# Optimization experiments

Measured on AMD Instinct MI355X. Metric: run time of the kernel, lower is better.

Reference implementation:

```python
"""Hybrid diffusion / flow-matching backbone block (DEPTH layers) over latent tokens with a context prefix.

Even layers: windowed GQA with per-head sink logits (mixer A) and global QK-RMSNorm GQA with 2-D axial
rotary (mixer B) as parallel head groups sharing one input projection and one output projection.
Odd layers: order-2 Hyena gated long convolution with implicit, exponentially windowed filters (mixer C).
Every layer: adaLN-modulated RMSNorm pre-norm, gated residual, then a squared-ReLU MLP sub-layer.
Context tokens go through the same weights, modulated by c_ctx, and read only context tokens.

Inputs:
  x      (BATCH, SEQ, D_MODEL)      noisy latent tokens, row = t // GRID_W, col = t % GRID_W
  c      (BATCH, D_MODEL)           per-sample conditioning (timestep + pooled condition)
  ctx    (BATCH, CTX_LEN, D_MODEL)  context tokens (un-noised prefix, no positions)
  c_ctx  (D_MODEL,)                 learned modulation vector for context tokens
  stacked per-layer parameters (see setup_inputs)
Output:
  (BATCH, SEQ, D_MODEL) latent stream after the final RMSNorm
"""
import math
import jax
import jax.numpy as jnp
from jax import lax
import numpy as np

D_MODEL = 2048
BATCH = 1
SEQ = 8192
DEPTH = 4

GRID_W = 64
CTX_LEN = 256
HEAD_DIM = 128
A_Q_HEADS = 8
A_KV_HEADS = 2
B_Q_HEADS = 8
B_KV_HEADS = 2
WINDOW = 128
ATTN_BLOCK = 128
ROPE_THETA = 10000.0
AXIS_DIM = HEAD_DIM // 2
Q_WIDTH = (A_Q_HEADS + B_Q_HEADS) * HEAD_DIM
KV_WIDTH = (A_KV_HEADS + B_KV_HEADS) * HEAD_DIM
ATTN_IN_WIDTH = Q_WIDTH + 2 * KV_WIDTH
HYENA_ORDER = 2
HYENA_IN_WIDTH = (HYENA_ORDER + 1) * D_MODEL
SHORT_CONV = 3
FILTER_EMB = 33
FILTER_HIDDEN = 64
DECAY_TARGET = 1e-2
FAST_DECAY_PCT = 0.3
SLOW_DECAY_PCT = 1.5
MAX_DECAY = math.log(DECAY_TARGET) / FAST_DECAY_PCT
MIN_DECAY = math.log(DECAY_TARGET) / SLOW_DECAY_PCT
D_FF = 4 * D_MODEL
N_MOD = 6
N_ATTN_LAYERS = (DEPTH + 1) // 2
N_HYENA_LAYERS = DEPTH // 2
EPS = 1e-6


def rms_norm(x, g):
    x32 = x.astype(jnp.float32)
    y = x32 * lax.rsqrt(jnp.mean(x32 * x32, axis=-1, keepdims=True) + EPS)
    return y.astype(x.dtype) * g


def modulate(h, shift, scale):
    return h * (1 + scale) + shift


def axial_rope_tables(n_tok):
    rows = n_tok // GRID_W
    row = jnp.repeat(jnp.arange(rows, dtype=jnp.float32), GRID_W)
    col = jnp.tile(jnp.arange(GRID_W, dtype=jnp.float32), rows)
    inv = ROPE_THETA ** (-jnp.arange(0, AXIS_DIM, 2, dtype=jnp.float32) / AXIS_DIM)
    ang_r = row[:, None] * inv[None]
    ang_c = col[:, None] * inv[None]
    return (jnp.cos(ang_r), jnp.sin(ang_r), jnp.cos(ang_c), jnp.sin(ang_c))


def _rotate(x, cos, sin):
    x1, x2 = jnp.split(x, 2, axis=-1)
    cos = cos[:, None, :].astype(x.dtype)
    sin = sin[:, None, :].astype(x.dtype)
    return jnp.concatenate([x1 * cos - x2 * sin, x2 * cos + x1 * sin], axis=-1)


def apply_axial_rope(x, rope):
    cos_r, sin_r, cos_c, sin_c = rope
    xr, xc = jnp.split(x, 2, axis=-1)
    return jnp.concatenate([_rotate(xr, cos_r, sin_r), _rotate(xc, cos_c, sin_c)], axis=-1)


def _split_cols(t, sizes):
    idx = [int(v) for v in np.cumsum(sizes)[:-1]]
    return jnp.split(t, idx, axis=-1)


def _heads(t):
    return t.reshape(t.shape[0], t.shape[1], -1, HEAD_DIM)


def _gqa(q, n_kv):
    b, s, hq, dh = q.shape
    return q.reshape(b, s, n_kv, hq // n_kv, dh)


def window_attention(q, k, v, k_ctx, v_ctx, sink):
    '''q (B,S,Hkv,G,dh) scaled and rotated; k,v (B,S,Hkv,dh); k_ctx,v_ctx (B,C,Hkv,dh); sink (Hkv*G,).
    Latent query i reads latent keys j with |i-j| <= WINDOW, all context keys and a sink logit, in one softmax.'''
    b, s, hkv, g, dh = q.shape
    nb = s // ATTN_BLOCK
    nw = -(-WINDOW // ATTN_BLOCK)
    kw_len = (2 * nw + 1) * ATTN_BLOCK
    n_ctx = k_ctx.shape[1]
    qb = q.reshape(b, nb, ATTN_BLOCK, hkv, g, dh)
    pad = ((0, 0), (nw * ATTN_BLOCK, nw * ATTN_BLOCK), (0, 0), (0, 0))
    kp = jnp.pad(k, pad).reshape(b, nb + 2 * nw, ATTN_BLOCK, hkv, dh)
    vp = jnp.pad(v, pad).reshape(b, nb + 2 * nw, ATTN_BLOCK, hkv, dh)
    kw = jnp.concatenate([kp[:, o:o + nb] for o in range(2 * nw + 1)], axis=2)
    vw = jnp.concatenate([vp[:, o:o + nb] for o in range(2 * nw + 1)], axis=2)
    blk = jnp.arange(nb)[:, None] * ATTN_BLOCK
    q_pos = blk + jnp.arange(ATTN_BLOCK)[None]
    k_pos = blk - nw * ATTN_BLOCK + jnp.arange(kw_len)[None]
    valid = (jnp.abs(k_pos[:, None, :] - q_pos[:, :, None]) <= WINDOW) & ((k_pos >= 0) & (k_pos < s))[:, None, :]
    s_loc = jnp.einsum('bnqhgd,bnkhd->bnhgqk', qb, kw).astype(jnp.float32)
    s_loc = jnp.where(valid[None, :, None, None], s_loc, -jnp.inf)
    s_ctx = jnp.einsum('bnqhgd,bchd->bnhgqc', qb, k_ctx).astype(jnp.float32)
    s_sink = jnp.broadcast_to(sink.astype(jnp.float32).reshape(hkv, g)[None, None, :, :, None, None], s_loc.shape[:-1] + (1,))
    p = jax.nn.softmax(jnp.concatenate([s_loc, s_ctx, s_sink], axis=-1), axis=-1).astype(v.dtype)
    o = (jnp.einsum('bnhgqk,bnkhd->bnqhgd', p[..., :kw_len], vw)
         + jnp.einsum('bnhgqc,bchd->bnqhgd', p[..., kw_len:kw_len + n_ctx], v_ctx))
    return o.reshape(b, s, hkv * g, dh)


def global_attention(q, k_all, v_all):
    '''q (B,S,Hkv,G,dh) scaled; k_all,v_all (B,C+S,Hkv,dh): all context keys plus all latent keys.
    Bidirectional softmax attention swept over ATTN_BLOCK-query blocks.'''
    b, s, hkv, g, dh = q.shape
    nb = s // ATTN_BLOCK
    qb = jnp.moveaxis(q.reshape(b, nb, ATTN_BLOCK, hkv, g, dh), 1, 0)

    def one_block(q_blk):
        sc = jnp.einsum('bqhgd,bkhd->bhgqk', q_blk, k_all).astype(jnp.float32)
        p = jax.nn.softmax(sc, axis=-1).astype(v_all.dtype)
        return jnp.einsum('bhgqk,bkhd->bqhgd', p, v_all)

    o = lax.map(one_block, qb)
    return jnp.moveaxis(o, 0, 1).reshape(b, s, hkv * g, dh)


def context_attention(q, k, v, sink=None):
    '''Context queries read only context keys (no positions). q (B,C,Hkv,G,dh) scaled; k,v (B,C,Hkv,dh).'''
    b, n, hkv, g, dh = q.shape
    sc = jnp.einsum('bqhgd,bkhd->bhgqk', q, k).astype(jnp.float32)
    if sink is not None:
        s_sink = jnp.broadcast_to(sink.astype(jnp.float32).reshape(hkv, g)[None, :, :, None, None], sc.shape[:-1] + (1,))
        p = jax.nn.softmax(jnp.concatenate([sc, s_sink], axis=-1), axis=-1)[..., :-1]
    else:
        p = jax.nn.softmax(sc, axis=-1)
    o = jnp.einsum('bhgqk,bkhd->bqhgd', p.astype(v.dtype), v)
    return o.reshape(b, n, hkv * g, dh)


def attention_mixer(h_lat, h_ctx, w_in, w_out, sink, q_norm, k_norm, rope, ctx_out):
    '''Parallel head groups A (windowed GQA + sink) and B (QK-norm global GQA), one input / one output projection.
    Projection columns: [qA | qB | kA | kB | vA | vB].'''
    b, s, _ = h_lat.shape
    n_ctx = h_ctx.shape[1]
    scale = HEAD_DIM ** -0.5
    kv_sizes = [A_KV_HEADS * HEAD_DIM, B_KV_HEADS * HEAD_DIM, A_KV_HEADS * HEAD_DIM, B_KV_HEADS * HEAD_DIM]
    q_sizes = [A_Q_HEADS * HEAD_DIM, B_Q_HEADS * HEAD_DIM]
    qa, qb, ka, kb, va, vb = [_heads(t) for t in _split_cols(h_lat @ w_in, q_sizes + kv_sizes)]
    qb = rms_norm(qb, q_norm)
    kb = rms_norm(kb, k_norm)
    qa, ka, qb, kb = [apply_axial_rope(t, rope) for t in (qa, ka, qb, kb)]
    ka_c, kb_c, va_c, vb_c = [_heads(t) for t in _split_cols(h_ctx @ w_in[:, Q_WIDTH:], kv_sizes)]
    kb_c = rms_norm(kb_c, k_norm)
    o_a = window_attention(_gqa(qa * scale, A_KV_HEADS), ka, va, ka_c, va_c, sink)
    o_b = global_attention(_gqa(qb * scale, B_KV_HEADS),
                           jnp.concatenate([kb_c, kb], axis=1), jnp.concatenate([vb_c, vb], axis=1))
    y_lat = jnp.concatenate([o_a, o_b], axis=2).reshape(b, s, Q_WIDTH) @ w_out
    if not ctx_out:
        return y_lat, None
    qa_c, qb_c = [_heads(t) for t in _split_cols(h_ctx @ w_in[:, :Q_WIDTH], q_sizes)]
    qb_c = rms_norm(qb_c, q_norm)
    o_ac = context_attention(_gqa(qa_c * scale, A_KV_HEADS), ka_c, va_c, sink)
    o_bc = context_attention(_gqa(qb_c * scale, B_KV_HEADS), kb_c, vb_c)
    y_ctx = jnp.concatenate([o_ac, o_bc], axis=2).reshape(b, n_ctx, Q_WIDTH) @ w_out
    return y_lat, y_ctx


def hyena_filters(n_tok, w1, b1, fr1, w2, b2, fr2, w3):
    '''Implicit per-channel filters of length n_tok from positions 0..n_tok-1: (n_tok, HYENA_ORDER, D_MODEL) f32.
    Filter index j acts at offset j - n_tok//2 (centred); decay window on |offset|.'''
    f32 = jnp.float32
    bands = (FILTER_EMB - 1) // 2
    t = jnp.linspace(0.0, 1.0, n_tok, dtype=f32)[:, None]
    w = 2.0 * math.pi * jnp.arange(n_tok, dtype=f32)[:, None] / n_tok
    f = jnp.linspace(1e-4, bands - 1, bands, dtype=f32)[None]
    feats = jnp.concatenate([t, jnp.cos(f * w), -jnp.sin(f * w)], axis=-1)
    hid = jnp.sin(fr1.astype(f32) * (feats @ w1.astype(f32) + b1.astype(f32)))
    hid = jnp.sin(fr2.astype(f32) * (hid @ w2.astype(f32) + b2.astype(f32)))
    h = (hid @ w3.astype(f32)).reshape(n_tok, HYENA_ORDER, D_MODEL)
    offs = jnp.abs(jnp.arange(n_tok) - n_tok // 2).astype(f32) * (2.0 / n_tok)
    deltas = jnp.abs(jnp.linspace(MIN_DECAY, MAX_DECAY, D_MODEL, dtype=f32))
    h = h * jnp.exp(-offs[:, None, None] * deltas[None, None, :])
    return h * lax.rsqrt(jnp.sum(h * h, axis=0, keepdims=True) + EPS)


def centred_long_conv(z, h):
    '''z (B, L, D), h (L, D): y[t] = sum_j h[j] z[t - (j - L//2)], via FFT with zero padding to 2L.'''
    n_tok = z.shape[1]
    n_fft = 2 * n_tok
    zf = jnp.fft.rfft(z.astype(jnp.float32), n=n_fft, axis=1)
    hf = jnp.fft.rfft(h, n=n_fft, axis=0)
    y = jnp.fft.irfft(zf * hf[None], n=n_fft, axis=1)[:, n_tok // 2:n_tok // 2 + n_tok]
    return y.astype(z.dtype)


def centred_short_conv(u, w, b):
    n_tok = u.shape[1]
    half = SHORT_CONV // 2
    up = jnp.pad(u, ((0, 0), (half, half), (0, 0)))
    return sum(up[:, k:k + n_tok] * w[k] for k in range(SHORT_CONV)) + b


def hyena_mixer(h, w_in, b_in, conv_w, conv_b, filt, skip, w_out, b_out):
    '''Order-2 Hyena: z1 = v; z2 = x1 * (h1 * z1 + d1 z1); y = x2 * (h2 * z2 + d2 z2); out projection.'''
    u = centred_short_conv(h @ w_in + b_in, conv_w, conv_b)
    x1, x2, v = jnp.split(u, HYENA_ORDER + 1, axis=-1)
    z = x1 * (centred_long_conv(v, filt[:, 0]) + v * skip[0])
    z = x2 * (centred_long_conv(z, filt[:, 1]) + z * skip[1])
    return z @ w_out + b_out


def sq_relu_mlp(h, w1, w2):
    return jnp.square(jax.nn.relu(h @ w1)) @ w2


def setup_inputs(seed: int = 0) -> dict:
    key = jax.random.key(seed)
    ks = iter(jax.random.split(key, 40))

    def nrm(shape, scale):
        return scale * jax.random.normal(next(ks), shape, jnp.float32)

    D = D_MODEL
    NA = N_ATTN_LAYERS
    NH = N_HYENA_LAYERS
    return {
        'x': nrm((BATCH, SEQ, D), 1.0),
        'c': nrm((BATCH, D), 1.0),
        'ctx': nrm((BATCH, CTX_LEN, D), 1.0),
        'c_ctx': nrm((D,), 1.0),
        'mod_w': nrm((DEPTH, D, N_MOD * D), 0.5 * D ** -0.5),
        'mod_b': nrm((DEPTH, N_MOD * D), 0.01),
        'norm_mix_g': 1.0 + nrm((DEPTH, D), 0.02),
        'norm_mlp_g': 1.0 + nrm((DEPTH, D), 0.02),
        'attn_w_in': nrm((NA, D, ATTN_IN_WIDTH), D ** -0.5),
        'attn_w_out': nrm((NA, Q_WIDTH, D), Q_WIDTH ** -0.5),
        'attn_sink': nrm((NA, A_Q_HEADS), 1.0),
        'attn_q_norm': 1.0 + nrm((NA, HEAD_DIM), 0.02),
        'attn_k_norm': 1.0 + nrm((NA, HEAD_DIM), 0.02),
        'hy_w_in': nrm((NH, D, HYENA_IN_WIDTH), D ** -0.5),
        'hy_b_in': nrm((NH, HYENA_IN_WIDTH), 0.01),
        'hy_conv_w': nrm((NH, SHORT_CONV, HYENA_IN_WIDTH), SHORT_CONV ** -0.5),
        'hy_conv_b': nrm((NH, HYENA_IN_WIDTH), 0.01),
        'hy_f_w1': nrm((NH, FILTER_EMB, FILTER_HIDDEN), FILTER_EMB ** -0.5),
        'hy_f_b1': nrm((NH, FILTER_HIDDEN), 0.1),
        'hy_f_freq1': 1.0 + nrm((NH, FILTER_HIDDEN), 0.02),
        'hy_f_w2': nrm((NH, FILTER_HIDDEN, FILTER_HIDDEN), FILTER_HIDDEN ** -0.5),
        'hy_f_b2': nrm((NH, FILTER_HIDDEN), 0.1),
        'hy_f_freq2': 1.0 + nrm((NH, FILTER_HIDDEN), 0.02),
        'hy_f_w3': nrm((NH, FILTER_HIDDEN, HYENA_ORDER * D), FILTER_HIDDEN ** -0.5),
        'hy_skip': nrm((NH, HYENA_ORDER, D), 0.5),
        'hy_w_out': nrm((NH, D, D), D ** -0.5),
        'hy_b_out': nrm((NH, D), 0.01),
        'mlp_w1': nrm((DEPTH, D, D_FF), D ** -0.5),
        'mlp_w2': nrm((DEPTH, D_FF, D), D_FF ** -0.5),
        'final_g': 1.0 + nrm((D,), 0.02),
    }


def reference(x, c, ctx, c_ctx, mod_w, mod_b, norm_mix_g, norm_mlp_g,
              attn_w_in, attn_w_out, attn_sink, attn_q_norm, attn_k_norm,
              hy_w_in, hy_b_in, hy_conv_w, hy_conv_b, hy_f_w1, hy_f_b1, hy_f_freq1,
              hy_f_w2, hy_f_b2, hy_f_freq2, hy_f_w3, hy_skip, hy_w_out, hy_b_out,
              mlp_w1, mlp_w2, final_g):
    n_lat = x.shape[1]
    n_ctx = ctx.shape[1]
    rope = axial_rope_tables(n_lat)
    last_ctx_layer = 2 * ((DEPTH - 1) // 2)
    c_act = jax.nn.silu(c)
    cc_act = jax.nn.silu(c_ctx)
    ctx_s = ctx
    for i in range(DEPTH):
        j = i // 2
        is_attn = (i % 2 == 0)
        ctx_updated = i < last_ctx_layer
        mod = (c_act @ mod_w[i] + mod_b[i])[:, None, :]
        sh1, sc1, g1, sh2, sc2, g2 = jnp.split(mod, N_MOD, axis=-1)
        h_lat = modulate(rms_norm(x, norm_mix_g[i]), sh1, sc1)
        if is_attn or ctx_updated:
            mod_c = cc_act @ mod_w[i] + mod_b[i]
            csh1, csc1, cg1, csh2, csc2, cg2 = jnp.split(mod_c, N_MOD, axis=-1)
            h_ctx = modulate(rms_norm(ctx_s, norm_mix_g[i]), csh1, csc1)
        if is_attn:
            y_lat, y_ctx = attention_mixer(h_lat, h_ctx, attn_w_in[j], attn_w_out[j], attn_sink[j],
                                           attn_q_norm[j], attn_k_norm[j], rope, ctx_updated)
        else:
            fparams = (hy_f_w1[j], hy_f_b1[j], hy_f_freq1[j], hy_f_w2[j], hy_f_b2[j], hy_f_freq2[j], hy_f_w3[j])
            y_lat = hyena_mixer(h_lat, hy_w_in[j], hy_b_in[j], hy_conv_w[j], hy_conv_b[j],
                                hyena_filters(n_lat, *fparams), hy_skip[j], hy_w_out[j], hy_b_out[j])
            if ctx_updated:
                y_ctx = hyena_mixer(h_ctx, hy_w_in[j], hy_b_in[j], hy_conv_w[j], hy_conv_b[j],
                                    hyena_filters(n_ctx, *fparams), hy_skip[j], hy_w_out[j], hy_b_out[j])
        x = x + g1 * y_lat
        x = x + g2 * sq_relu_mlp(modulate(rms_norm(x, norm_mlp_g[i]), sh2, sc2), mlp_w1[i], mlp_w2[i])
        if ctx_updated:
            ctx_s = ctx_s + cg1 * y_ctx
            ctx_s = ctx_s + cg2 * sq_relu_mlp(modulate(rms_norm(ctx_s, norm_mlp_g[i]), csh2, csc2), mlp_w1[i], mlp_w2[i])
    return rms_norm(x, final_g)
```

## Files before the change

### kernel.hip

```cpp
#include <hip/hip_runtime.h>
#include <cstdio>
#include <cstdint>
#define MK_ONE_LAUNCH 1
namespace pg8 {
#define PG8_LAS __attribute__((address_space(3)))
typedef unsigned short bf16_t;
typedef short bf16x8 __attribute__((ext_vector_type(8)));
typedef float f32x4 __attribute__((ext_vector_type(4)));
typedef unsigned u32x4 __attribute__((ext_vector_type(4)));
constexpr int BM = 256, BK = 64, HALF = 128, HTB = HALF * BK * 2  , STAGE_BYTES = 8 * HTB, NXCD = 8, WGM = 8;

__host__ __device__ __forceinline__ int lds_byte(int r, int c) { const int st = (r >> 4) * 2 + (c >> 5), rr = r & 15, cc = c & 31, ob = rr * 64 + cc * 2; return st * 1024 + (ob ^ (((ob >> 9) & 1) << 5)); }
__host__ __device__ __forceinline__ void stage_rc(int b, int& R, int& C) { const int st = b / 1024, sb = b % 1024, swz = sb ^ (((sb >> 9) & 1) << 5); R = (st >> 1) * 16 + swz / 64; C = (st & 1) * 32 + (swz % 64) / 2; }
__host__ __device__ __forceinline__ int perm32(int rho) { const int n = rho >> 4, i = rho & 15; return 8 * (i >> 2) + 4 * n + (i & 3); }

struct Unit { int pm, pn; };
struct Gemm { const bf16_t* A; const bf16_t* Bt; int M, N, K; };

struct StaticOrder {
    int nM, nN, nwg, G, c;
    __host__ __device__ void init(int M, int N, int G_, int c_) { nM = M / BM; nN = N / BM; nwg = nM * nN; G = G_; c = c_; }
    __host__ __device__ bool next(int i, Unit& u) const {
        const long L = (long)i * G + c; if (L >= nwg) return false;
        int wgid = (int)L; { const int q = nwg / NXCD, r = nwg % NXCD, xcd = wgid % NXCD, off = wgid / NXCD; wgid = (xcd < r ? xcd * (q + 1) : r * (q + 1) + (xcd - r) * q) + off; }
        const int nig = WGM * nN, gid = wgid / nig, fm = gid * WGM, gsz = (nM - fm) < WGM ? (nM - fm) : WGM;
        u.pm = fm + ((wgid % nig) % gsz); u.pn = (wgid % nig) / gsz; return true;
    }
    __device__ __forceinline__ void a_ready(const Unit&) const {}
    __device__ __forceinline__ void done(const Unit&) const {}
};

__device__ __forceinline__ unsigned cvt_pk_bf16(float lo, float hi) { unsigned r; asm volatile("v_cvt_pk_bf16_f32 %0, %1, %2" : "=v"(r) : "v"(lo), "v"(hi)); return r; }

template <int ACT> struct EpiBf16 {
    static constexpr bool PERM = true, AFTER_DRAIN = false;
    bf16_t* O; int ldc; const float* bias;
    __device__ __forceinline__ void operator()(const f32x4 (&acc)[2][2][4][2], const Unit& u, int wr, int wc, int fr, int fq) const {
        const int row0 = u.pm * BM + wr * 64 + fr; const int col0 = u.pn * BM + wc * 32 + 8 * fq;
        f32x4 bv[2][2];
#pragma unroll
        for (int bj = 0; bj < 2; ++bj)
#pragma unroll
            for (int n = 0; n < 2; ++n) bv[bj][n] = bias ? *(const f32x4*)(bias + col0 + bj * HALF + 4 * n) : (f32x4){0.f, 0.f, 0.f, 0.f};
#pragma unroll
        for (int ai = 0; ai < 2; ++ai)
#pragma unroll
            for (int m = 0; m < 4; ++m) { bf16_t* rowp = O + (size_t)(row0 + ai * HALF + m * 16) * ldc + col0;
#pragma unroll
                for (int bj = 0; bj < 2; ++bj) { f32x4 v0 = acc[ai][bj][m][0] + bv[bj][0], v1 = acc[ai][bj][m][1] + bv[bj][1];
                    if (ACT == 1) {
#pragma unroll
                        for (int j = 0; j < 4; ++j) { const float a = fmaxf(v0[j], 0.f), b = fmaxf(v1[j], 0.f); v0[j] = a * a; v1[j] = b * b; } }
                    u32x4 w; w.x = cvt_pk_bf16(v0[0], v0[1]); w.y = cvt_pk_bf16(v0[2], v0[3]); w.z = cvt_pk_bf16(v1[0], v1[1]); w.w = cvt_pk_bf16(v1[2], v1[3]);
                    *(u32x4*)(rowp + bj * HALF) = w; } }
    }
};
struct EpiResGate {
    static constexpr bool PERM = false, AFTER_DRAIN = false;
    float* X; int ldc; const float* bias; const float* gate_lat; const float* gate_ctx; int ctx_pm;
    __device__ __forceinline__ void operator()(const f32x4 (&acc)[2][2][4][2], const Unit& u, int wr, int wc, int fr, int fq) const {
        const int row0 = u.pm * BM + wr * 64 + fr, col0 = u.pn * BM + wc * 32 + 4 * fq;
        const float* gate = (u.pm >= ctx_pm) ? gate_ctx : gate_lat;
        f32x4 bv[2][2], gv[2][2];
#pragma unroll
        for (int bj = 0; bj < 2; ++bj)
#pragma unroll
            for (int n = 0; n < 2; ++n) { bv[bj][n] = bias ? *(const f32x4*)(bias + col0 + bj * HALF + n * 16) : (f32x4){0.f, 0.f, 0.f, 0.f};
                gv[bj][n] = *(const f32x4*)(gate + col0 + bj * HALF + n * 16); }
#pragma unroll
        for (int ai = 0; ai < 2; ++ai)
#pragma unroll
            for (int m = 0; m < 4; ++m) { float* rowp = X + (size_t)(row0 + ai * HALF + m * 16) * ldc + col0;
#pragma unroll
                for (int bj = 0; bj < 2; ++bj)
#pragma unroll
                    for (int n = 0; n < 2; ++n) { f32x4* p = (f32x4*)(rowp + bj * HALF + n * 16); const f32x4 old = *p; *p = old + gv[bj][n] * (acc[ai][bj][m][n] + bv[bj][n]); } }
    }
};

template <class Epi, class Sched, bool ALIGN_EPI = false, bool SP2 = false>
__device__ __forceinline__ void gemm_phase(PG8_LAS unsigned char* lds, const Gemm g, const Sched& S, const Epi& E, const int tid) {
    const int wid = __builtin_amdgcn_readfirstlane(tid >> 6), lane = tid & 63, wr = wid >> 2, wc = wid & 3, fr = lane & 15, fq = lane >> 4;
    const int K = g.K, nt = K / BK;
    unsigned voffA[2], voffB[2];
#pragma unroll
    for (int i = 0; i < 2; ++i) { int R, C; stage_rc(tid * 16 + i * 8192, R, C); const int Rb = Epi::PERM ? ((R & ~31) + perm32(R & 31)) : R;
        voffA[i] = (unsigned)(R * K + C) * 2u; voffB[i] = (unsigned)(Rb * K + C) * 2u; }
    const size_t kstep = (size_t)(BK * 2);
    const size_t hstep = (size_t)HALF * K * 2;
    const size_t tstep = 2 * hstep;
    const unsigned ldsw = (unsigned)wid * 1024u;
    const int aoff = lds_byte(wr * 64 + fr, fq * 8), boff = lds_byte(wc * 32 + fr, fq * 8);
#define PG8_SA(b, h) (((b) * 2 + (h)) * HTB)
#define PG8_SB(b, h) ((4 + (b) * 2 + (h)) * HTB)
#define PG8_STAGE(bufoff, gbase, voff) do { _Pragma("unroll") for (int _i = 0; _i < 2; ++_i) \
        __builtin_amdgcn_global_load_lds((const unsigned*)((const char*)(gbase) + (voff)[_i]), (PG8_LAS unsigned*)(lds + (bufoff) + ldsw + _i * 8192), 16, 0, 0); } while (0)
#define PG8_LDA(dst, b, h) do { _Pragma("unroll") for (int m = 0; m < 4; ++m) _Pragma("unroll") for (int k = 0; k < 2; ++k) dst[m][k] = *(const PG8_LAS bf16x8*)(lds + PG8_SA(b, h) + aoff + m * 2048 + k * 1024); } while (0)
#define PG8_LDB(dst, b, h) do { _Pragma("unroll") for (int n = 0; n < 2; ++n) _Pragma("unroll") for (int k = 0; k < 2; ++k) dst[n][k] = *(const PG8_LAS bf16x8*)(lds + PG8_SB(b, h) + boff + n * 2048 + k * 1024); } while (0)
#define PG8_MMA(ai, bj, At, Bt) do { __builtin_amdgcn_s_setprio(1); _Pragma("unroll") for (int m = 0; m < 4; ++m) _Pragma("unroll") for (int n = 0; n < 2; ++n) _Pragma("unroll") for (int k = 0; k < 2; ++k) \
        acc[ai][bj][m][n] = __builtin_amdgcn_mfma_f32_16x16x32_bf16(Bt[n][k], At[m][k], acc[ai][bj][m][n], 0, 0, 0); __builtin_amdgcn_s_setprio(0); } while (0)
#define PG8_WAIT_V(n) asm volatile("s_waitcnt vmcnt(" #n ")" ::: "memory")
#define PG8_WAIT_L(n) asm volatile("s_waitcnt lgkmcnt(" #n ")" ::: "memory")
#define PG8_BAR __builtin_amdgcn_s_barrier()
#define PG8_SCHED __builtin_amdgcn_sched_barrier(0)
    Unit cur, nxt; int ui = 0;
    if (!S.next(0, cur)) return;
    f32x4 acc[2][2][4][2];
#pragma unroll
    for (int a = 0; a < 2; ++a)
#pragma unroll
        for (int b = 0; b < 2; ++b)
#pragma unroll
            for (int m = 0; m < 4; ++m)
#pragma unroll
                for (int n = 0; n < 2; ++n) acc[a][b][m][n] = (f32x4){0.f, 0.f, 0.f, 0.f};
    bf16x8 At[4][2], B0[2][2], B1[2][2];
    const char* cA = (const char*)g.A + (size_t)cur.pm * tstep; const char* cB = (const char*)g.Bt + (size_t)cur.pn * tstep;
    S.a_ready(cur);
    if constexpr (SP2) {
        PG8_STAGE(PG8_SB(0, 0), cB, voffB); PG8_STAGE(PG8_SB(0, 1), cB + hstep, voffB); PG8_STAGE(PG8_SA(0, 0), cA, voffA); PG8_STAGE(PG8_SA(0, 1), cA + hstep, voffA);
        if (wr == 1) PG8_BAR;
        PG8_WAIT_V(2); PG8_BAR;
        PG8_STAGE(PG8_SB(1, 0), cB + kstep, voffB); PG8_STAGE(PG8_SA(1, 0), cA + kstep, voffA); PG8_STAGE(PG8_SB(1, 1), cB + hstep + kstep, voffB);
        PG8_WAIT_V(6); PG8_BAR;
    } else {
        PG8_STAGE(PG8_SB(0, 0), cB, voffB); PG8_STAGE(PG8_SA(0, 0), cA, voffA); PG8_STAGE(PG8_SB(0, 1), cB + hstep, voffB); PG8_STAGE(PG8_SA(0, 1), cA + hstep, voffA);
        if (wr == 1) PG8_BAR;
        PG8_WAIT_V(4); PG8_BAR;
        PG8_STAGE(PG8_SB(1, 0), cB + kstep, voffB); PG8_STAGE(PG8_SA(1, 0), cA + kstep, voffA); PG8_STAGE(PG8_SB(1, 1), cB + hstep + kstep, voffB);
        PG8_WAIT_V(6); PG8_BAR;
    }
    for (;;) {
        const bool has_next = S.next(ui + 1, nxt);
        const char* nA = has_next ? (const char*)g.A + (size_t)nxt.pm * tstep : cA; const char* nB = has_next ? (const char*)g.Bt + (size_t)nxt.pn * tstep : cB;
        for (int t = 0; t < nt; t += 2) {
            const bool last = (t == nt - 2);
            const char* a1 = cA + (size_t)(t + 1) * kstep;
            const char* a2 = last ? nA : cA + (size_t)(t + 2) * kstep; const char* b2 = last ? nB : cB + (size_t)(t + 2) * kstep;
            const char* a3 = a2 + kstep; const char* b3 = b2 + kstep;
            if (last && has_next) S.a_ready(nxt);
            if constexpr (SP2) {
            PG8_LDB(B0, 0, 0); PG8_LDB(B1, 0, 1); PG8_SCHED; PG8_LDA(At, 0, 0); PG8_STAGE(PG8_SA(1, 1), a1 + hstep, voffA);
            PG8_WAIT_V(8); PG8_WAIT_L(0); PG8_BAR; PG8_MMA(0, 0, At, B0); PG8_MMA(0, 1, At, B1); PG8_BAR; PG8_SCHED;
            PG8_LDA(At, 0, 1); PG8_STAGE(PG8_SB(0, 0), b2, voffB); PG8_STAGE(PG8_SB(0, 1), b2 + hstep, voffB); PG8_STAGE(PG8_SA(0, 0), a2, voffA);
            PG8_WAIT_V(8); PG8_WAIT_L(0); PG8_BAR; PG8_MMA(1, 0, At, B0); PG8_MMA(1, 1, At, B1); PG8_BAR; PG8_SCHED;
            PG8_LDB(B0, 1, 0); PG8_LDB(B1, 1, 1); PG8_SCHED; PG8_LDA(At, 1, 0); PG8_STAGE(PG8_SA(0, 1), a2 + hstep, voffA);
            PG8_WAIT_V(8); PG8_WAIT_L(0); PG8_BAR; PG8_MMA(0, 0, At, B0); PG8_MMA(0, 1, At, B1); PG8_BAR; PG8_SCHED;
            PG8_LDA(At, 1, 1); PG8_STAGE(PG8_SB(1, 0), b3, voffB); PG8_STAGE(PG8_SB(1, 1), b3 + hstep, voffB); PG8_STAGE(PG8_SA(1, 0), a3, voffA);
            PG8_WAIT_V(8); PG8_WAIT_L(0); PG8_BAR; PG8_MMA(1, 0, At, B0); PG8_MMA(1, 1, At, B1); PG8_BAR; PG8_SCHED;
            } else {
            PG8_LDB(B0, 0, 0); PG8_SCHED; PG8_LDA(At, 0, 0); PG8_STAGE(PG8_SA(1, 1), a1 + hstep, voffA);
            PG8_WAIT_L(8); PG8_BAR; PG8_WAIT_L(0); PG8_MMA(0, 0, At, B0); PG8_BAR; PG8_SCHED;
            PG8_LDB(B1, 0, 1); PG8_STAGE(PG8_SB(0, 0), b2, voffB);
            PG8_BAR; PG8_WAIT_L(0); PG8_MMA(0, 1, At, B1); PG8_BAR;
            PG8_LDA(At, 0, 1); PG8_STAGE(PG8_SA(0, 0), a2, voffA);
            PG8_BAR; PG8_WAIT_L(0); PG8_MMA(1, 0, At, B0); PG8_BAR; PG8_SCHED;
            PG8_STAGE(PG8_SB(0, 1), b2 + hstep, voffB);
            PG8_WAIT_V(6); PG8_BAR; PG8_MMA(1, 1, At, B1); PG8_BAR;
            PG8_LDB(B0, 1, 0); PG8_SCHED; PG8_LDA(At, 1, 0); PG8_STAGE(PG8_SA(0, 1), a2 + hstep, voffA);
            PG8_WAIT_L(8); PG8_BAR; PG8_WAIT_L(0); PG8_MMA(0, 0, At, B0); PG8_BAR; PG8_SCHED;
            PG8_LDB(B1, 1, 1); PG8_STAGE(PG8_SB(1, 0), b3, voffB);
            PG8_BAR; PG8_WAIT_L(0); PG8_MMA(0, 1, At, B1); PG8_BAR;
            PG8_LDA(At, 1, 1); PG8_STAGE(PG8_SA(1, 0), a3, voffA);
            PG8_BAR; PG8_WAIT_L(0); PG8_MMA(1, 0, At, B0); PG8_BAR; PG8_SCHED;
            PG8_STAGE(PG8_SB(1, 1), b3 + hstep, voffB);
            PG8_WAIT_V(6); PG8_BAR; PG8_MMA(1, 1, At, B1); PG8_BAR;
            }
        }
        if constexpr (ALIGN_EPI) { if (wr == 0) PG8_BAR; }
        if constexpr (!Epi::AFTER_DRAIN) { E(acc, cur, wr, wc, fr, fq); S.done(cur); }
        if (!has_next) break;
#pragma unroll
        for (int a = 0; a < 2; ++a)
#pragma unroll
            for (int b = 0; b < 2; ++b)
#pragma unroll
                for (int m = 0; m < 4; ++m)
#pragma unroll
                    for (int n = 0; n < 2; ++n) acc[a][b][m][n] = (f32x4){0.f, 0.f, 0.f, 0.f};
        cur = nxt; cA = nA; cB = nB; ++ui;
        if constexpr (ALIGN_EPI) { if (wr == 1) PG8_BAR; }
    }
    PG8_WAIT_V(0);
    if constexpr (!ALIGN_EPI) { if (wr == 0) PG8_BAR; }
    PG8_BAR;
    if constexpr (Epi::AFTER_DRAIN) { E.fused(acc, cur, wr, wc, fr, fq, lds, wid, lane); S.done(cur); }
#undef PG8_SA
#undef PG8_SB
#undef PG8_STAGE
#undef PG8_LDA
#undef PG8_LDB
#undef PG8_MMA
#undef PG8_WAIT_V
#undef PG8_WAIT_L
#undef PG8_BAR
#undef PG8_SCHED
}
}
#ifndef PG8_SP2
#define PG8_SP2 true
#endif
#ifndef PG8_ALIGN
#define PG8_ALIGN true
#endif
#ifndef MK_ONE_LAUNCH
#define MK_ONE_LAUNCH 0
#endif

constexpr int D = 2048, S = 8192, C = 256, R = S + C, DEPTH = 4, HD = 128;
constexpr int AW = 3072, HW = 6144, FF = 8192, NMODW = 6 * D;
constexpr float EPS = 1e-6f;
constexpr float QSCALE = 0.08838834764831845f;
constexpr float MIN_DECAY = -3.0701134573253944f, MAX_DECAY = -15.350567286626973f;
constexpr int NWAVES = 8, NTHREADS = 512;

constexpr size_t MiB = 1u << 20;
constexpr size_t WS_CTL = 0, CTL_ZERO_BYTES = 1 * MiB;
constexpr size_t WS_WAIN = 1 * MiB;
constexpr size_t WS_WAOUT = WS_WAIN + 24 * MiB;
constexpr size_t WS_WHIN = WS_WAOUT + 16 * MiB;
constexpr size_t WS_WHOUT = WS_WHIN + 48 * MiB;
constexpr size_t WS_WM1 = WS_WHOUT + 16 * MiB;
constexpr size_t WS_WM2 = WS_WM1 + 128 * MiB;
constexpr size_t WS_X = WS_WM2 + 128 * MiB;
constexpr size_t WS_H = WS_X + 66 * MiB;
constexpr size_t WS_QKV = WS_H + 33 * MiB;
constexpr size_t WS_KP = WS_QKV + 50 * MiB;
constexpr size_t WS_VP = WS_KP + 9 * MiB;
constexpr size_t WS_O = WS_VP + 9 * MiB;
constexpr size_t WS_U = WS_O + 33 * MiB;
constexpr size_t WS_UP = WS_U + 132 * MiB;
constexpr size_t WS_XV = WS_UP + 99 * MiB;
constexpr size_t WS_ZC = WS_XV + 99 * MiB;
constexpr size_t WS_FILT = WS_ZC + 33 * MiB;
constexpr size_t WS_FILTC = WS_FILT + 256 * MiB;
constexpr size_t WS_HID = WS_FILTC + 4 * MiB;
constexpr size_t WS_MISC = WS_HID + 5 * MiB;
constexpr size_t WS_END = WS_MISC + 2 * MiB;
constexpr int MO_MOD = 0, MO_MODC = MO_MOD + 4 * NMODW, MO_RCOS = MO_MODC + 4 * NMODW, MO_RSIN = MO_RCOS + 128 * 32, MO_FPART = MO_RSIN + 128 * 32, MO_FPARTC = MO_FPART + 2 * 4096 * 16, MO_END = MO_FPARTC + 4096;
static_assert((size_t)MO_END * 4 <= 2 * MiB, "misc");
constexpr int CW_BAR = 4096;

constexpr int LDS_BYTES = 147456;
constexpr int MISC_OFF = LDS_BYTES - 256;

#define GAS __attribute__((address_space(1)))
#define LAS __attribute__((address_space(3)))
typedef unsigned short bf16;
typedef unsigned v4u __attribute__((ext_vector_type(4)));
typedef unsigned v2u __attribute__((ext_vector_type(2)));
typedef float f32x4 __attribute__((ext_vector_type(4)));
#define LDS_WAIT() asm volatile("s_waitcnt lgkmcnt(0)" ::: "memory")
__device__ __forceinline__ unsigned f2bf(float f) { unsigned u = __builtin_bit_cast(unsigned, f); return (u + 0x7fffu + ((u >> 16) & 1u)) >> 16; }
__device__ __forceinline__ unsigned pk2(float lo, float hi) { return f2bf(lo) | (f2bf(hi) << 16); }
__device__ __forceinline__ float bf2f(unsigned b) { return __builtin_bit_cast(float, b << 16); }
__device__ __forceinline__ float xl_dpp_b1(float v) { return __builtin_bit_cast(float, __builtin_amdgcn_update_dpp(0, __builtin_bit_cast(int, v), 0xB1, 0xF, 0xF, true)); }
__device__ __forceinline__ float xl_dpp_4e(float v) { return __builtin_bit_cast(float, __builtin_amdgcn_update_dpp(0, __builtin_bit_cast(int, v), 0x4E, 0xF, 0xF, true)); }
__device__ __forceinline__ float xl_swz4(float v)  { return __builtin_bit_cast(float, __builtin_amdgcn_ds_swizzle(__builtin_bit_cast(int, v), 0x101F)); }
__device__ __forceinline__ float xl_swz8(float v)  { return __builtin_bit_cast(float, __builtin_amdgcn_ds_swizzle(__builtin_bit_cast(int, v), 0x201F)); }
__device__ __forceinline__ float xl_swz16(float v) { return __builtin_bit_cast(float, __builtin_amdgcn_ds_swizzle(__builtin_bit_cast(int, v), 0x401F)); }
__device__ __forceinline__ float xl_x32(float v) { const unsigned u = __builtin_bit_cast(unsigned, v); auto rr = __builtin_amdgcn_permlane32_swap(u, u, false, false);
    return __builtin_bit_cast(float, (unsigned)((threadIdx.x & 32) ? rr[0] : rr[1])); }
__device__ __forceinline__ float wave_sum(float v) {
    v += xl_dpp_b1(v); v += xl_dpp_4e(v); v += xl_swz4(v); v += xl_swz8(v); v += xl_swz16(v);
    { const unsigned u = __builtin_bit_cast(unsigned, v); auto rr = __builtin_amdgcn_permlane32_swap(u, u, false, false); v = __builtin_bit_cast(float, (unsigned)rr[0]) + __builtin_bit_cast(float, (unsigned)rr[1]); }
    return v;
}
__device__ __forceinline__ float wave_max(float v) {
    v = fmaxf(v, xl_dpp_b1(v)); v = fmaxf(v, xl_dpp_4e(v)); v = fmaxf(v, xl_swz4(v)); v = fmaxf(v, xl_swz8(v)); v = fmaxf(v, xl_swz16(v));
    { const unsigned u = __builtin_bit_cast(unsigned, v); auto rr = __builtin_amdgcn_permlane32_swap(u, u, false, false); v = fmaxf(__builtin_bit_cast(float, (unsigned)rr[0]), __builtin_bit_cast(float, (unsigned)rr[1])); }
    return v;
}
#define XB_SPIN_CAP_OVERRIDE 1
#define XB_TMO      128
#define XB_XCNT(j)  (256  + 64 * (j))
#define XB_XSUB(j)  (1280 + 64 * (j))
#define XB_XGEN(j)  (2304 + 64 * (j))
#define XB_TOP      3328
#define XB_TOPGEN   3392
#define XCD_BAR_WORDS 3456
#define XB_SPIN_CAP (1u << 22)

__device__ __forceinline__ unsigned xb_ld(unsigned* p)              { return __hip_atomic_load(p, __ATOMIC_RELAXED, __HIP_MEMORY_SCOPE_AGENT); }
__device__ __forceinline__ unsigned xb_add(unsigned* p, unsigned v) { return __hip_atomic_fetch_add(p, v, __ATOMIC_RELAXED, __HIP_MEMORY_SCOPE_AGENT); }
__device__ __forceinline__ unsigned xb_xcc_id() { return (unsigned)__builtin_amdgcn_s_getreg((3 << 11) | 20) & 0xFu; }
#define XB_SPIN(cond, bar) do { unsigned _sp = 0; while (cond) { __builtin_amdgcn_s_sleep(1); \
    if ((++_sp & 255u) == 0u) { if (xb_ld(&(bar)[XB_TMO])) break; if (_sp > XB_SPIN_CAP) { atomicAdd(&(bar)[XB_TMO], 1u); break; } } } } while (0)

struct XcdBarrier {
    unsigned* bar; unsigned x;
    volatile LAS unsigned* st;
};

__device__ __forceinline__ XcdBarrier xcd_barrier_post(unsigned* bar, volatile LAS unsigned* st) {
    XcdBarrier b; b.bar = bar; b.x = xb_xcc_id(); b.st = st;
    if (threadIdx.x == 0) (void)xb_add(&bar[XB_XCNT(b.x)], 1u);
    return b;
}
__device__ __forceinline__ void xcd_barrier_complete(unsigned* bar, unsigned x, unsigned& nloc, unsigned& nx) {
    const unsigned G = gridDim.x * gridDim.y * gridDim.z;
    unsigned sum, cnt, mine, sp = 0u;
    for (;;) {
        sum = 0u; cnt = 0u; mine = 0u;
#pragma unroll
        for (unsigned j = 0; j < 16; ++j) { const unsigned c = xb_ld(&bar[XB_XCNT(j)]); sum += c; cnt += (c > 0u) ? 1u : 0u; mine = (j == x) ? c : mine; }
        if (sum == G) break;
        __builtin_amdgcn_s_sleep(1);
        if ((++sp & 255u) == 0u) { if (xb_ld(&bar[XB_TMO])) break; if (sp > XB_SPIN_CAP) { atomicAdd(&bar[XB_TMO], 1u); break; } }
    }
    nloc = mine > 0u ? mine : 1u; nx = cnt > 0u ? cnt : 1u;
}

__device__ __forceinline__ void xcd_barrier(const XcdBarrier& b) {
    asm volatile("s_waitcnt vmcnt(0)" ::: "memory");
    __syncthreads();
    if (threadIdx.x == 0) {
        unsigned* bar = b.bar;
        __builtin_amdgcn_s_waitcnt(0);
        unsigned nloc = b.st[0], nx = b.st[1];
        if (nloc == 0u) { xcd_barrier_complete(bar, b.x, nloc, nx); b.st[0] = nloc; b.st[1] = nx; }
        const unsigned old = xb_add(&bar[XB_XSUB(b.x)], 1u);
        const unsigned gen = old / nloc;
        if (old + 1u == (gen + 1u) * nloc) {
            __builtin_amdgcn_fence(__ATOMIC_RELEASE, "agent");
            asm volatile("s_waitcnt vmcnt(0)" ::: "memory");
            const unsigned og = xb_add(&bar[XB_TOP], 1u);
            const unsigned tg = og / nx;
            if (og + 1u == (tg + 1u) * nx) xb_add(&bar[XB_TOPGEN], 1u);
            else XB_SPIN(xb_ld(&bar[XB_TOPGEN]) == tg, bar);
            __builtin_amdgcn_fence(__ATOMIC_ACQUIRE, "agent");
            xb_add(&bar[XB_XGEN(b.x)], 1u);
            asm volatile("s_waitcnt vmcnt(0)" ::: "memory");
        } else {
            XB_SPIN(xb_ld(&bar[XB_XGEN(b.x)]) == gen, bar);
            __builtin_amdgcn_fence(__ATOMIC_ACQUIRE, "agent");
            asm volatile("s_waitcnt vmcnt(0)" ::: "memory");
        }
    }
    __syncthreads();
}

__device__ __forceinline__ void p0_transpose_item(const float* W, int K, int N, bf16* WT, LAS float* scr, int item, int lane) {
    const int nblk = N / 32, kb = item / nblk, nb = item % nblk, k0 = 64 * kb, n0 = 32 * nb;
#pragma unroll 8
    for (int i = 0; i < 32; ++i) { const int kk = 2 * i + (lane >> 5); scr[kk * 33 + (lane & 31)] = W[(size_t)(k0 + kk) * N + n0 + (lane & 31)]; }
    LDS_WAIT();
    const int c = lane & 7;
#pragma unroll
    for (int j = 0; j < 4; ++j) { const int n = (lane >> 3) + 8 * j; const LAS float* s = scr + (8 * c) * 33 + n;
        v4u o; o.x = pk2(s[0 * 33], s[1 * 33]); o.y = pk2(s[2 * 33], s[3 * 33]); o.z = pk2(s[4 * 33], s[5 * 33]); o.w = pk2(s[6 * 33], s[7 * 33]);
        *(v4u*)(WT + (size_t)(n0 + n) * K + k0 + 8 * c) = o; }
    LDS_WAIT();
}
__device__ __forceinline__ void transpose_mat(const float* W, int K, int N, bf16* WT, LAS float* scr, int gw, int NGW, int lane) {
    const int items = (K / 64) * (N / 32);
    for (int it = gw; it < items; it += NGW) p0_transpose_item(W, K, N, WT, scr, it, lane);
}

struct Ctx {
    LAS unsigned char* lds; int tid, lane, wave, bid, G, gw, NGW;
};

__device__ __forceinline__ void phase_prologue(const Ctx& F, const float* const* in, unsigned char* ws) {
    float* misc = (float*)(ws + WS_MISC);
    LAS float* scr = (LAS float*)(F.lds + F.wave * 16384);
    for (int j = 0; j < 2; ++j) {
        transpose_mat(in[8] + (size_t)j * D * AW, D, AW, (bf16*)(ws + WS_WAIN) + (size_t)j * AW * D, scr, F.gw, F.NGW, F.lane);
        transpose_mat(in[9] + (size_t)j * D * D, D, D, (bf16*)(ws + WS_WAOUT) + (size_t)j * D * D, scr, F.gw, F.NGW, F.lane);
        transpose_mat(in[13] + (size_t)j * D * HW, D, HW, (bf16*)(ws + WS_WHIN) + (size_t)j * HW * D, scr, F.gw, F.NGW, F.lane);
        transpose_mat(in[25] + (size_t)j * D * D, D, D, (bf16*)(ws + WS_WHOUT) + (size_t)j * D * D, scr, F.gw, F.NGW, F.lane);
    }
    for (int i = 0; i < 4; ++i) {
        transpose_mat(in[27] + (size_t)i * D * FF, D, FF, (bf16*)(ws + WS_WM1) + (size_t)i * FF * D, scr, F.gw, F.NGW, F.lane);
        transpose_mat(in[28] + (size_t)i * FF * D, FF, D, (bf16*)(ws + WS_WM2) + (size_t)i * D * FF, scr, F.gw, F.NGW, F.lane);
    }
    {
        f32x4* X4 = (f32x4*)(ws + WS_X); const f32x4* x4 = (const f32x4*)in[0]; const f32x4* c4 = (const f32x4*)in[2];
        const int gt = F.bid * NTHREADS + F.tid, NGT = F.G * NTHREADS;
        for (int i = gt; i < S * D / 4; i += NGT) X4[i] = x4[i];
        for (int i = gt; i < C * D / 4; i += NGT) X4[S * D / 4 + i] = c4[i];
        for (int i = gt; i < 128 * 32; i += NGT) { const int pos = i >> 5, k = i & 31; const float inv = powf(10000.0f, -(float)(2 * k) / 64.0f); const float a = (float)pos * inv;
            misc[MO_RCOS + i] = cosf(a); misc[MO_RSIN + i] = sinf(a); }
    }
    {
        float* HID = (float*)(ws + WS_HID);
        for (int p = F.gw; p < 2 * S + C; p += F.NGW) {
            int j, i, n; if (p < 2 * S) { j = p >> 13; i = p & (S - 1); n = S; } else { j = 0; i = p - 2 * S; n = C; }
            const float tt = (float)i / (float)(n - 1);
            const float w = (6.283185307179586f * (float)i) / (float)n;
            const int k = (F.lane - 1) & 15; const float fk = 1e-4f + (float)k * ((15.0f - 1e-4f) / 15.0f);
            const float feat = F.lane == 0 ? tt : (F.lane <= 16 ? cosf(fk * w) : (F.lane <= 32 ? -sinf(fk * w) : 0.f));
            const float* w1 = in[17] + (size_t)j * 33 * 64; const float* w2 = in[20] + (size_t)j * 64 * 64;
            float a = in[18][j * 64 + F.lane];
            for (int f = 0; f < 33; ++f) a += __builtin_bit_cast(float, __builtin_amdgcn_readlane(__builtin_bit_cast(int, feat), f)) * w1[f * 64 + F.lane];
            const float h1 = sinf(in[19][j * 64 + F.lane] * a);
            float b = in[21][j * 64 + F.lane];
            for (int q = 0; q < 64; ++q) b += __builtin_bit_cast(float, __builtin_amdgcn_readlane(__builtin_bit_cast(int, h1), q)) * w2[q * 64 + F.lane];
            HID[(size_t)p * 64 + F.lane] = sinf(in[22][j * 64 + F.lane] * b);
        }
    }
    __syncthreads();
    {
        LAS float* s_c = (LAS float*)F.lds; LAS float* s_cc = s_c + D; LAS f32x4* red = (LAS f32x4*)(F.lds + 16384);
        for (int k = F.tid; k < D; k += NTHREADS) { const float a = in[1][k], b = in[3][k]; s_c[k] = a / (1.0f + expf(-a)); s_cc[k] = b / (1.0f + expf(-b)); }
        __syncthreads();
        for (int item = F.bid; item < 4 * 48; item += F.G) {
            const int layer = item / 48, chunk = item % 48, col4 = chunk * 64 + F.lane;
            const f32x4* Wp = (const f32x4*)(in[4] + (size_t)layer * D * NMODW) + col4;
            f32x4 a0 = {0.f, 0.f, 0.f, 0.f}, a1 = {0.f, 0.f, 0.f, 0.f};
#pragma unroll 8
            for (int k = F.wave; k < D; k += 8) { const f32x4 w = Wp[(size_t)k * (NMODW / 4)]; a0 += w * s_c[k]; a1 += w * s_cc[k]; }
            red[(F.wave * 2 + 0) * 64 + F.lane] = a0; red[(F.wave * 2 + 1) * 64 + F.lane] = a1;
            __syncthreads();
            if (F.wave < 2) { f32x4 s = {0.f, 0.f, 0.f, 0.f};
#pragma unroll
                for (int w = 0; w < 8; ++w) s += red[(w * 2 + F.wave) * 64 + F.lane];
                s += ((const f32x4*)(in[5] + (size_t)layer * NMODW))[col4];
                ((f32x4*)(misc + (F.wave ? MO_MODC : MO_MOD) + layer * NMODW))[col4] = s; }
            __syncthreads();
        }
    }
}

__device__ __forceinline__ void phase_filters(const Ctx& F, const float* const* in, unsigned char* ws) {
    float* misc = (float*)(ws + WS_MISC); const float* HID = (const float*)(ws + WS_HID);
    LAS float* red = (LAS float*)F.lds;
    {
        bf16* rg = (bf16*)(ws + WS_FILT);
        for (int q = F.bid * NTHREADS + F.tid; q < 2 * 4096 * 128; q += F.G * NTHREADS) { const int row = q >> 7, e = q & 127; rg[(size_t)row * 8320 + (e < 65 ? e : 8192 + e)] = 0; }
    }
    for (int item = F.bid; item < 2048 + 64; item += F.G) {
        const bool isctx = item >= 2048; int j, g, it, n;
        if (!isctx) { j = item >> 10; g = (item >> 4) & 63; it = item & 15; n = S; } else { j = 0; g = item - 2048; it = 0; n = C; }
        const int i = it * 512 + F.wave * 64 + F.lane; const bool act = i < n;
        const f32x4* hp = (const f32x4*)(HID + ((size_t)(isctx ? 2 * S : j * S) + (act ? i : 0)) * 64);
        float hr[64];
#pragma unroll
        for (int k = 0; k < 16; ++k) { const f32x4 t = hp[k]; hr[4 * k] = t.x; hr[4 * k + 1] = t.y; hr[4 * k + 2] = t.z; hr[4 * k + 3] = t.w; }
        const float offs = fabsf((float)(i - n / 2)) * (2.0f / (float)n);
        float* dstc = (float*)(ws + WS_FILTC); bf16* dstr = (bf16*)(ws + WS_FILT) + (size_t)j * 4096 * 8320;
        for (int o = 0; o < 64; ++o) {
            const int od = g * 64 + o; const float* w3p = in[23] + (size_t)j * 64 * 4096 + od;
            float a = 0.f;
#pragma unroll
            for (int k = 0; k < 64; ++k) a += hr[k] * w3p[(size_t)k * 4096];
            const int d = od & (D - 1); const float delta = fabsf(MIN_DECAY + (float)d * ((MAX_DECAY - MIN_DECAY) / (float)(D - 1)));
            const float h = a * expf(-offs * delta);
            if (act) { if (isctx) dstc[(size_t)od * C + i] = h; else dstr[(size_t)od * 8320 + 8256 - i] = (bf16)f2bf(h); }
            const float ss = wave_sum(act ? h * h : 0.f);
            if (F.lane == 0) red[F.wave * 64 + o] = ss;
        }
        __syncthreads();
        if (F.tid < 64) { float s = 0.f;
#pragma unroll
            for (int w = 0; w < 8; ++w) s += red[w * 64 + F.tid];
            const int od = g * 64 + F.tid;
            if (isctx) misc[MO_FPARTC + od] = s; else misc[MO_FPART + (j * 4096 + od) * 16 + it] = s; }
        __syncthreads();
    }
}

__device__ __forceinline__ void phase_norm_mod(const Ctx& F, const float* X, bf16* H, int nrows, const float* g, const float* shL, const float* scL, const float* shC, const float* scC) {
    for (int r = F.gw; r < nrows; r += F.NGW) {
        const f32x4* xr = (const f32x4*)(X + (size_t)r * D) + F.lane;
        const f32x4* sh = (const f32x4*)(r < S ? shL : shC) + F.lane; const f32x4* sc = (const f32x4*)(r < S ? scL : scC) + F.lane; const f32x4* g4 = (const f32x4*)g + F.lane;
        f32x4 v[8]; float ss = 0.f;
#pragma unroll
        for (int j = 0; j < 8; ++j) { v[j] = xr[64 * j]; ss += (v[j].x * v[j].x + v[j].y * v[j].y) + (v[j].z * v[j].z + v[j].w * v[j].w); }
        const float rstd = 1.0f / sqrtf(wave_sum(ss) * (1.0f / D) + EPS);
        v2u* o = (v2u*)(H + (size_t)r * D) + F.lane;
#pragma unroll
        for (int j = 0; j < 8; ++j) { const f32x4 y = (v[j] * rstd) * g4[64 * j]; const f32x4 z = y * (1.0f + sc[64 * j]) + sh[64 * j];
            v2u w; w.x = pk2(z.x, z.y); w.y = pk2(z.z, z.w); o[64 * j] = w; }
    }
}
__device__ __forceinline__ void phase_final_norm(const Ctx& F, const float* X, float* out, const float* g) {
    for (int r = F.gw; r < S; r += F.NGW) {
        const f32x4* xr = (const f32x4*)(X + (size_t)r * D) + F.lane; const f32x4* g4 = (const f32x4*)g + F.lane;
        f32x4 v[8]; float ss = 0.f;
#pragma unroll
        for (int j = 0; j < 8; ++j) { v[j] = xr[64 * j]; ss += (v[j].x * v[j].x + v[j].y * v[j].y) + (v[j].z * v[j].z + v[j].w * v[j].w); }
        const float rstd = 1.0f / sqrtf(wave_sum(ss) * (1.0f / D) + EPS);
        f32x4* o = (f32x4*)(out + (size_t)r * D) + F.lane;
#pragma unroll
        for (int j = 0; j < 8; ++j) o[64 * j] = (v[j] * rstd) * g4[64 * j];
    }
}

__device__ __forceinline__ void phase_kprep(const Ctx& F, const bf16* QKV, bf16* KP, bf16* VP, const float* knorm, const float* rcos, const float* rsin) {
    const int p = F.lane & 31, half = F.lane >> 5, da = half * 64 + p, db = da + 32;
    for (int r = F.gw; r < R; r += F.NGW) {
        const bool lat = r < S; const int kr = lat ? C + r : r - S;
        const int pos = half == 0 ? (r >> 6) : (r & 63);
        const float cs = lat ? rcos[pos * 32 + p] : 1.0f, sn = lat ? rsin[pos * 32 + p] : 0.0f;
#pragma unroll
        for (int h = 0; h < 4; ++h) {
            const bf16* src = QKV + (size_t)r * AW + 2048 + h * HD;
            float a = bf2f(src[da]), b = bf2f(src[db]);
            if (h >= 2) { const float ss = wave_sum(a * a + b * b); const float rstd = 1.0f / sqrtf(ss * (1.0f / HD) + EPS); a = a * rstd * knorm[da]; b = b * rstd * knorm[db]; }
            const float oa = a * cs - b * sn, ob = b * cs + a * sn;
            bf16* dst = KP + (size_t)kr * 512 + h * HD; dst[da] = (bf16)f2bf(oa); dst[db] = (bf16)f2bf(ob);
            ((unsigned*)(VP + (size_t)kr * 512 + h * HD))[F.lane] = ((const unsigned*)(QKV + (size_t)r * AW + 2560 + h * HD))[F.lane];
        }
    }
}

__device__ __forceinline__ void phase_attn_naive(const Ctx& F, const bf16* QKV, const bf16* KP, const bf16* VP, bf16* O, int nq, const float* sink, const float* qnorm, const float* rcos, const float* rsin) {
    LAS float* qs = (LAS float*)(F.lds + F.wave * 1024); LAS float* outs = qs + 128;
    const int p = F.lane & 31, half = F.lane >> 5, da = half * 64 + p, db = da + 32;
    const int ks = F.lane & 31, dh = F.lane >> 5;
    for (int it = F.gw; it < nq * 16; it += F.NGW) {
        const int r = it >> 4, h = it & 15; const bool lat = r < S;
        {
            const bf16* src = QKV + (size_t)r * AW + h * HD;
            float a = bf2f(src[da]), b = bf2f(src[db]);
            if (h >= 8) { const float ss = wave_sum(a * a + b * b); const float rstd = 1.0f / sqrtf(ss * (1.0f / HD) + EPS); a = a * rstd * qnorm[da]; b = b * rstd * qnorm[db]; }
            const int pos = half == 0 ? (r >> 6) : (r & 63);
            const float cs = lat ? rcos[pos * 32 + p] : 1.0f, sn = lat ? rsin[pos * 32 + p] : 0.0f;
            qs[da] = (a * cs - b * sn) * QSCALE; qs[db] = (b * cs + a * sn) * QSCALE;
            LDS_WAIT();
        }
        const int kvh = h < 8 ? (h >> 2) : 2 + ((h - 8) >> 2);
        int lo = 0, nl = 0;
        if (lat) { if (h < 8) { lo = r - 128 < 0 ? 0 : r - 128; const int hi = r + 128 > S - 1 ? S - 1 : r + 128; nl = hi - lo + 1; } else { lo = 0; nl = S; } }
        const int total = C + nl;
        float m = -1e30f, l = 0.f; float o[64];
#pragma unroll
        for (int d = 0; d < 64; ++d) o[d] = 0.f;
        if (h < 8 && ks == 0) { m = sink[h]; l = 1.0f; }
        const int nsteps = (total + 31) >> 5;
        for (int st = 0; st < nsteps; ++st) {
            const int kk = st * 32 + ks; const bool valid = kk < total; const int kc = valid ? kk : 0;
            const int krow = kc < C ? kc : C + lo + (kc - C);
            const v4u* kp = (const v4u*)(KP + (size_t)krow * 512 + kvh * HD + dh * 64); const v4u* vp = (const v4u*)(VP + (size_t)krow * 512 + kvh * HD + dh * 64);
            float s = 0.f;
#pragma unroll
            for (int c = 0; c < 8; ++c) { const v4u kv = kp[c]; const LAS f32x4* q4 = (const LAS f32x4*)(qs + dh * 64) + 2 * c; const f32x4 qa = q4[0], qb = q4[1];
                s += bf2f(kv.x & 0xffffu) * qa.x + bf2f(kv.x >> 16) * qa.y + bf2f(kv.y & 0xffffu) * qa.z + bf2f(kv.y >> 16) * qa.w
                   + bf2f(kv.z & 0xffffu) * qb.x + bf2f(kv.z >> 16) * qb.y + bf2f(kv.w & 0xffffu) * qb.z + bf2f(kv.w >> 16) * qb.w; }
            s += xl_x32(s);
            if (valid) {
                const float mn = fmaxf(m, s), al = expf(m - mn), pp = expf(s - mn); l = l * al + pp; m = mn;
#pragma unroll
                for (int c = 0; c < 8; ++c) { const v4u vv = vp[c];
                    o[8 * c + 0] = o[8 * c + 0] * al + pp * bf2f(vv.x & 0xffffu); o[8 * c + 1] = o[8 * c + 1] * al + pp * bf2f(vv.x >> 16);
                    o[8 * c + 2] = o[8 * c + 2] * al + pp * bf2f(vv.y & 0xffffu); o[8 * c + 3] = o[8 * c + 3] * al + pp * bf2f(vv.y >> 16);
                    o[8 * c + 4] = o[8 * c + 4] * al + pp * bf2f(vv.z & 0xffffu); o[8 * c + 5] = o[8 * c + 5] * al + pp * bf2f(vv.z >> 16);
                    o[8 * c + 6] = o[8 * c + 6] * al + pp * bf2f(vv.w & 0xffffu); o[8 * c + 7] = o[8 * c + 7] * al + pp * bf2f(vv.w >> 16); }
            }
        }
        const float M = wave_max(m), f = expf(m - M); const float L = 0.5f * wave_sum(l * f); const float rl = 1.0f / L;
#pragma unroll
        for (int d = 0; d < 64; ++d) { float sd = o[d] * f;
            sd += xl_dpp_b1(sd); sd += xl_dpp_4e(sd); sd += xl_swz4(sd); sd += xl_swz8(sd); sd += xl_swz16(sd);
            if (ks == 0) outs[dh * 64 + d] = sd * rl; }
        LDS_WAIT();
        ((unsigned*)(O + (size_t)r * D + h * HD))[F.lane] = pk2(outs[2 * F.lane], outs[2 * F.lane + 1]);
        LDS_WAIT();
    }
}

__device__ __forceinline__ void phase_shortconv(const Ctx& F, const bf16* UP, bf16* XV, const float* cw, const float* cb, int nrows) {
    LAS float* scr = (LAS float*)(F.lds + F.wave * 16896);
    const int ntb = nrows / 64;
    for (int it = F.gw; it < ntb * 96; it += F.NGW) {
        const int tb = it / 96, cbk = it % 96, r0 = tb * 64, c0 = cbk * 64;
        const int slo = tb < 128 ? 0 : S, shi = tb < 128 ? S : R;
        const int c = c0 + F.lane; const float w0 = cw[c], w1 = cw[HW + c], w2 = cw[2 * HW + c], bb = cb[c];
        float prev = (r0 - 1 >= slo) ? bf2f(UP[(size_t)(r0 - 1) * HW + c]) : 0.f; float cur = bf2f(UP[(size_t)r0 * HW + c]);
        for (int t = 0; t < 64; ++t) { const int r = r0 + t; const float nxt = (r + 1 < shi) ? bf2f(UP[(size_t)(r + 1) * HW + c]) : 0.f;
            scr[F.lane * 65 + t] = w0 * prev + w1 * cur + w2 * nxt + bb; prev = cur; cur = nxt; }
        LDS_WAIT();
        for (int cc = 0; cc < 64; ++cc) XV[(size_t)(c0 + cc) * R + r0 + F.lane] = (bf16)f2bf(scr[cc * 65 + F.lane]);
        LDS_WAIT();
    }
}

__device__ __forceinline__ void conv_naive(const LAS float* zs, const LAS float* Ts, int n, int tid, float (&acc)[16]) {
#pragma unroll
    for (int q = 0; q < 16; ++q) acc[q] = 0.f;
    const int half = n >> 1;
    for (int s = 0; s < n; ++s) { const float zv = zs[s];
#pragma unroll
        for (int q = 0; q < 16; ++q) { const int t = tid + 512 * q; const int idx = t - s + half; const bool ok = ((unsigned)idx < (unsigned)n) && (t < n);
            const float tv = Ts[ok ? idx : 0]; acc[q] += ok ? zv * tv : 0.f; } }
}
__device__ __forceinline__ void phase_longconv_naive(const Ctx& F, const bf16* XV, bf16* ZC, const float* FILT, const float* FILTC, const float* fpart, const float* fpartc, const float* skip, bool with_ctx, bool with_lat) {
    LAS float* zs = (LAS float*)F.lds; LAS float* Ts = zs + S; LAS float* z2 = Ts + S;
    const int nitems = with_ctx ? 2 * D : D;
    for (int it = (with_lat ? 0 : D) + F.bid; it < nitems; it += F.G) {
        const bool isctx = it >= D; const int c = isctx ? it - D : it, n = isctx ? C : S, base = isctx ? S : 0;
        const bf16* vsrc = XV + (size_t)(2 * D + c) * R + base; const bf16* x1 = XV + (size_t)c * R + base; const bf16* x2 = XV + (size_t)(D + c) * R + base;
        float s0, s1;
        if (isctx) { s0 = 1.0f / sqrtf(fpartc[c] + EPS); s1 = 1.0f / sqrtf(fpartc[D + c] + EPS); }
        else { float a = 0.f, b = 0.f; for (int k = 0; k < 16; ++k) { a += fpart[c * 16 + k]; b += fpart[(D + c) * 16 + k]; } s0 = 1.0f / sqrtf(a + EPS); s1 = 1.0f / sqrtf(b + EPS); }
        const float* T0 = isctx ? FILTC + (size_t)c * C : FILT + (size_t)c * S; const float* T1 = isctx ? FILTC + (size_t)(D + c) * C : FILT + (size_t)(D + c) * S;
        for (int t = F.tid; t < n; t += NTHREADS) { zs[t] = bf2f(vsrc[t]); Ts[t] = T0[t]; }
        __syncthreads();
        float acc[16];
        conv_naive(zs, Ts, n, F.tid, acc);
        const float sk0 = skip[c], sk1 = skip[D + c];
#pragma unroll
        for (int q = 0; q < 16; ++q) { const int t = F.tid + 512 * q; if (t < n) z2[t] = bf2f(x1[t]) * (s0 * acc[q] + zs[t] * sk0); }
        __syncthreads();
        for (int t = F.tid; t < n; t += NTHREADS) Ts[t] = T1[t];
        __syncthreads();
        conv_naive(z2, Ts, n, F.tid, acc);
#pragma unroll
        for (int q = 0; q < 16; ++q) { const int t = F.tid + 512 * q; if (t < n) ZC[(size_t)c * R + base + t] = (bf16)f2bf(bf2f(x2[t]) * (s1 * acc[q] + z2[t] * sk1)); }
        __syncthreads();
    }
}
__device__ __forceinline__ void phase_transpose_zc(const Ctx& F, const bf16* ZC, bf16* O, int nrows) {
    LAS float* scr = (LAS float*)(F.lds + F.wave * 16896);
    const int ntb = nrows / 64;
    for (int it = F.gw; it < ntb * 32; it += F.NGW) {
        const int tb = it / 32, cbk = it % 32, r0 = tb * 64, c0 = cbk * 64;
        for (int cc = 0; cc < 64; ++cc) scr[cc * 65 + F.lane] = bf2f(ZC[(size_t)(c0 + cc) * R + r0 + F.lane]);
        LDS_WAIT();
        for (int t = 0; t < 64; ++t) O[(size_t)(r0 + t) * D + c0 + F.lane] = (bf16)f2bf(scr[F.lane * 65 + t]);
        LDS_WAIT();
    }
}
namespace att {
using bf16x8 = __attribute__((ext_vector_type(8))) short;
using s16x4  = __attribute__((ext_vector_type(4))) short;
using f32x16 = __attribute__((ext_vector_type(16))) float;
using u32x4  = __attribute__((ext_vector_type(4))) unsigned;
constexpr int KVBLK = 64, LDQ = AW, LDK = 512, LDO = D;
constexpr float SCALE = 0.088388347648318440f;
constexpr float THR = 8.f;
constexpr int SDEPTH = 1;
constexpr int SHM_V = KVBLK * 128 * 2, SHM_K = KVBLK * 128 * 2, SHM_ATTN = 2 * SHM_V + 2 * SHM_K + 8 * 64 * 4;
#define KSWZ(row, colB) ((row) * 256 + ((colB) ^ (((row) & 7) << 4)))
#define SBAR() __builtin_amdgcn_sched_barrier(0)
__device__ __forceinline__ int crow(int r, int hi) { return (r & 3) + 8 * (r >> 2) + 4 * hi; }
__device__ __forceinline__ unsigned cvtpk(float lo, float hi) { unsigned r; asm volatile("v_cvt_pk_bf16_f32 %0, %1, %2" : "=v"(r) : "v"(lo), "v"(hi)); return r; }

__device__ __forceinline__ void partialSM(f32x16& p0, f32x16& p1, float& m_reg, float& mn, float& alpha) {
  constexpr float Cc = SCALE * 1.4426950408889634f;
  float pmax = p0[0]; for (int r = 1; r < 16; ++r) pmax = fmaxf(pmax, p0[r]); for (int r = 0; r < 16; ++r) pmax = fmaxf(pmax, p1[r]);
  { auto rr = __builtin_amdgcn_permlane32_swap(__float_as_uint(pmax), __float_as_uint(pmax), false, false);
    pmax = fmaxf(__uint_as_float(rr[0]), __uint_as_float(rr[1])); }
  if (__builtin_expect(__all(pmax - m_reg <= THR / SCALE), 1)) { mn = m_reg; alpha = 1.f; }
  else { mn = fmaxf(m_reg, pmax); alpha = __builtin_amdgcn_exp2f((m_reg - mn) * Cc); m_reg = mn; }
  float mnC = -mn * Cc;
  for (int r = 0; r < 16; ++r) p0[r] = fmaf(p0[r], Cc, mnC); for (int r = 0; r < 16; ++r) p1[r] = fmaf(p1[r], Cc, mnC);
  for (int r = 0; r < 16; ++r) p0[r] = __builtin_amdgcn_exp2f(p0[r]);
}
__device__ __forceinline__ void finishSM(f32x16& p0, f32x16& p1, float alpha, float& l_reg, bf16x8& pa0, bf16x8& pa1, bf16x8& pa2, bf16x8& pa3) {
  for (int r = 0; r < 16; ++r) p1[r] = __builtin_amdgcn_exp2f(p1[r]);
  float ps = 0; for (int r = 0; r < 16; ++r) ps += p0[r]; for (int r = 0; r < 16; ++r) ps += p1[r];
  { auto rr = __builtin_amdgcn_permlane32_swap(__float_as_uint(ps), __float_as_uint(ps), false, false);
    ps = __uint_as_float(rr[0]) + __uint_as_float(rr[1]); }
  l_reg = l_reg * alpha + ps;
#define PK4(P, BASE, OUT) do { unsigned a0 = cvtpk(P[BASE + 0], P[BASE + 1]), a1 = cvtpk(P[BASE + 2], P[BASE + 3]);   \
    unsigned b0 = cvtpk(P[BASE + 4], P[BASE + 5]), b1 = cvtpk(P[BASE + 6], P[BASE + 7]);                              \
    auto r0 = __builtin_amdgcn_permlane32_swap(a0, b0, false, false); auto r1 = __builtin_amdgcn_permlane32_swap(a1, b1, false, false); \
    u32x4 w = {r0[0], r1[0], r0[1], r1[1]}; OUT = *reinterpret_cast<bf16x8*>(&w); } while (0)
  PK4(p0, 0, pa0); PK4(p0, 8, pa1); PK4(p1, 0, pa2); PK4(p1, 8, pa3);
#undef PK4
}
__device__ __forceinline__ void qkt(f32x16& p0, f32x16& p1, const char* Ks, const bf16x8* qr, int r32, int hi) {
  p0 = f32x16{}; p1 = f32x16{};
  for (int d0 = 0; d0 < 8; ++d0) { int cb = (d0 * 16 + hi * 8) * 2;
    bf16x8 b0 = *reinterpret_cast<const bf16x8*>(Ks + KSWZ(r32, cb));
    bf16x8 b1 = *reinterpret_cast<const bf16x8*>(Ks + KSWZ(32 + r32, cb));
    p0 = __builtin_amdgcn_mfma_f32_32x32x16_bf16(b0, qr[d0], p0, 0, 0, 0);
    p1 = __builtin_amdgcn_mfma_f32_32x32x16_bf16(b1, qr[d0], p1, 0, 0, 0); }
}
__device__ __forceinline__ int v_st(int k, int c) { const int kk = (k & ~0xC) | ((k & 4) << 1) | ((k & 8) >> 1); return ((kk >> 3) * 4 + (c >> 5)) * 512 + ((kk & 7) * 32 + (c & 31)) * 2; }
__device__ __forceinline__ int v_rd_base(int lane) { return ((lane & 3) << 3) | (((lane >> 2) & 3) << 6) | (((lane >> 4) & 1) << 5) | (((lane >> 5) & 1) << 8); }
constexpr int v_rd_off(int d0, int ks, int half) { return d0 * 512 + ks * 4096 + half * 2048; }
template <int OFF> __device__ __forceinline__ s16x4 tr_read(int vb) {
  s16x4 r; asm volatile("ds_read_b64_tr_b16 %0, %1 offset:%2" : "=&v"(r) : "v"(vb), "i"(OFF) : "memory"); return r;
}
template <int D0> __device__ __forceinline__ void pv_one(f32x16& od, int vb, bf16x8 pa0, bf16x8 pa1, bf16x8 pa2, bf16x8 pa3) {
  const s16x4 l0 = tr_read<v_rd_off(D0, 0, 0)>(vb), h0 = tr_read<v_rd_off(D0, 0, 1)>(vb), l1 = tr_read<v_rd_off(D0, 1, 0)>(vb), h1 = tr_read<v_rd_off(D0, 1, 1)>(vb);
  const s16x4 l2 = tr_read<v_rd_off(D0, 2, 0)>(vb), h2 = tr_read<v_rd_off(D0, 2, 1)>(vb), l3 = tr_read<v_rd_off(D0, 3, 0)>(vb), h3 = tr_read<v_rd_off(D0, 3, 1)>(vb);
  asm volatile("s_waitcnt lgkmcnt(0)" ::: "memory"); SBAR();
#define PK(L, H) (bf16x8){L[0], L[1], L[2], L[3], H[0], H[1], H[2], H[3]}
  od = __builtin_amdgcn_mfma_f32_32x32x16_bf16(pa0, PK(l0, h0), od, 0, 0, 0);
  od = __builtin_amdgcn_mfma_f32_32x32x16_bf16(pa1, PK(l1, h1), od, 0, 0, 0);
  od = __builtin_amdgcn_mfma_f32_32x32x16_bf16(pa2, PK(l2, h2), od, 0, 0, 0);
  od = __builtin_amdgcn_mfma_f32_32x32x16_bf16(pa3, PK(l3, h3), od, 0, 0, 0);
#undef PK
}
__device__ __forceinline__ void pv_d0(f32x16* o, int vb, bf16x8 pa0, bf16x8 pa1, bf16x8 pa2, bf16x8 pa3) {
  pv_one<0>(o[0], vb, pa0, pa1, pa2, pa3); pv_one<1>(o[1], vb, pa0, pa1, pa2, pa3); pv_one<2>(o[2], vb, pa0, pa1, pa2, pa3); pv_one<3>(o[3], vb, pa0, pa1, pa2, pa3);
}

struct Unit {
    const bf16* Qb;
    const bf16* Kh;
    const bf16* Vh;
    bf16* Ob;
    int NT;
    int lat0;
    int i0;
    int windowed;
    int norm_q;
    float sink; int has_sink;
};

__device__ __forceinline__ void window_mask(f32x16& p0, f32x16& p1, int base, int hi) {
#pragma unroll
  for (int r = 0; r < 16; ++r) { const int d0 = base + crow(r, hi), d1 = d0 + 32;
    p0[r] = (d0 >= -128 && d0 <= 128) ? p0[r] : -__builtin_inff();
    p1[r] = (d1 >= -128 && d1 <= 128) ? p1[r] : -__builtin_inff(); }
}

__device__ __forceinline__ void attn_unit(const Unit u, const float* __restrict__ qn, const float* __restrict__ rcos, const float* __restrict__ rsin, char* lds, const int tid) {
  const int wid = tid >> 6, lane = tid & 63, r32 = lane & 31, hi = lane >> 5;
  char* V_lds = lds; char* K_lds = lds + 2 * SHM_V;
  float* wsx = (float*)(lds + 2 * SHM_V + 2 * SHM_K) + wid * 64; float* li_l = wsx; float* al_l = wsx + 32;
  float m_reg = u.has_sink ? u.sink * (1.0f / SCALE) : -1e30f, l_reg = u.has_sink ? 1.f : 0.f; f32x16 o[4] = {}; bf16x8 qr[8];
  const int qpos = u.i0 + wid * 32 + r32;
  {
    const bf16* Qw = u.Qb + (long)(wid * 32 + r32) * LDQ + hi * 8;
    float qf[8][8];
#pragma unroll
    for (int d0 = 0; d0 < 8; ++d0) { const u32x4 raw = *reinterpret_cast<const u32x4*>(Qw + d0 * 16);
#pragma unroll
      for (int e = 0; e < 4; ++e) { qf[d0][2 * e] = bf2f(raw[e] & 0xffffu); qf[d0][2 * e + 1] = bf2f(raw[e] >> 16); } }
    if (u.norm_q) { float ss = 0.f;
#pragma unroll
      for (int d0 = 0; d0 < 8; ++d0)
#pragma unroll
        for (int e = 0; e < 8; ++e) ss += qf[d0][e] * qf[d0][e];
      ss += xl_x32(ss);
      const float rstd = 1.0f / sqrtf(ss * (1.0f / 128.0f) + EPS);
#pragma unroll
      for (int d0 = 0; d0 < 8; ++d0) { const f32x4 g0 = *(const f32x4*)(qn + d0 * 16 + hi * 8), g1 = *(const f32x4*)(qn + d0 * 16 + hi * 8 + 4);
        qf[d0][0] *= rstd * g0.x; qf[d0][1] *= rstd * g0.y; qf[d0][2] *= rstd * g0.z; qf[d0][3] *= rstd * g0.w;
        qf[d0][4] *= rstd * g1.x; qf[d0][5] *= rstd * g1.y; qf[d0][6] *= rstd * g1.z; qf[d0][7] *= rstd * g1.w; } }
    if (u.i0 >= 0) {
#pragma unroll
      for (int hf = 0; hf < 2; ++hf) { const int pos = hf == 0 ? (qpos >> 6) : (qpos & 63);
#pragma unroll
        for (int dd = 0; dd < 2; ++dd) { const int pb = pos * 32 + dd * 16 + hi * 8;
          const f32x4 c0 = *(const f32x4*)(rcos + pb), c1 = *(const f32x4*)(rcos + pb + 4), s0 = *(const f32x4*)(rsin + pb), s1 = *(const f32x4*)(rsin + pb + 4);
          const float cs[8] = {c0.x, c0.y, c0.z, c0.w, c1.x, c1.y, c1.z, c1.w}, sn[8] = {s0.x, s0.y, s0.z, s0.w, s1.x, s1.y, s1.z, s1.w};
#pragma unroll
          for (int e = 0; e < 8; ++e) { const float a = qf[4 * hf + dd][e], b = qf[4 * hf + dd + 2][e];
            qf[4 * hf + dd][e] = a * cs[e] - b * sn[e]; qf[4 * hf + dd + 2][e] = b * cs[e] + a * sn[e]; } } } }
#pragma unroll
    for (int d0 = 0; d0 < 8; ++d0) { u32x4 w = {cvtpk(qf[d0][0], qf[d0][1]), cvtpk(qf[d0][2], qf[d0][3]), cvtpk(qf[d0][4], qf[d0][5]), cvtpk(qf[d0][6], qf[d0][7])}; qr[d0] = *reinterpret_cast<bf16x8*>(&w); }
  }
  const int sr = tid >> 4, sc = (tid & 15) * 8, vst0 = v_st(sr, sc), vst1 = v_st(32 + sr, sc);
  const int vb0 = (int)(uintptr_t)V_lds + v_rd_base(lane);
  const bf16* Kh = u.Kh; const bf16* Vh = u.Vh; const int lat0 = u.lat0;
  struct { bf16x8 vs0, vs1, ks0, ks1; } sr_[SDEPTH];
#define KOFF(t) (64 * (t) + ((t) >= 4 ? lat0 : 0))
#define SLOAD(i, k0) do { const long _k = (k0); sr_[i].vs0 = *reinterpret_cast<const bf16x8*>(&Vh[(_k + sr) * LDK + sc]); sr_[i].vs1 = *reinterpret_cast<const bf16x8*>(&Vh[(_k + 32 + sr) * LDK + sc]); \
    sr_[i].ks0 = *reinterpret_cast<const bf16x8*>(&Kh[(_k + sr) * LDK + sc]); sr_[i].ks1 = *reinterpret_cast<const bf16x8*>(&Kh[(_k + 32 + sr) * LDK + sc]); } while (0)
#define SWRITE(b, i) do { *(bf16x8*)(V_lds + (b) * SHM_V + vst0) = sr_[i].vs0;          \
    *(bf16x8*)(V_lds + (b) * SHM_V + vst1) = sr_[i].vs1; int kc = sc * 2;               \
    *(bf16x8*)(K_lds + (b) * SHM_K + KSWZ(sr, kc)) = sr_[i].ks0;                       \
    *(bf16x8*)(K_lds + (b) * SHM_K + KSWZ(32 + sr, kc)) = sr_[i].ks1; } while (0)
#define SWAIT() do { if constexpr (SDEPTH == 2) asm volatile("s_waitcnt vmcnt(4)" ::: "memory"); else asm volatile("s_waitcnt vmcnt(0)" ::: "memory"); } while (0)
#define RESC(a) do { if (__any((a) < 1.f)) { if (hi == 0) al_l[r32] = (a); asm volatile("s_waitcnt lgkmcnt(0)" ::: "memory"); \
    for (int d = 0; d < 4; ++d) for (int r = 0; r < 16; ++r) o[d][r] *= al_l[crow(r, hi)]; } } while (0)
#define WMASK(P0, P1, t) do { if (u.windowed && (t) >= 4) { const int _b = KOFF(t) - C - qpos; if (__any(_b < -128 || _b + 63 > 128)) window_mask(P0, P1, _b, hi); } } while (0)
  f32x16 pA0, pA1, pB0, pB1; float mnA, mnB, alA, alB; bf16x8 pa0, pa1, pa2, pa3; const int NT = u.NT;
  constexpr int SE = 0, SO = SDEPTH - 1;
  SLOAD(SE, KOFF(0)); asm volatile("s_waitcnt vmcnt(0)" ::: "memory"); SWRITE(0, SE); __syncthreads();
  qkt(pA0, pA1, K_lds, qr, r32, hi); WMASK(pA0, pA1, 0); partialSM(pA0, pA1, m_reg, mnA, alA);
  SLOAD(SO, KOFF(1)); if constexpr (SDEPTH == 2) { if (2 < NT) SLOAD(SE, KOFF(2)); }
  SWAIT(); SWRITE(1, SO); __syncthreads();
  for (int j = 1; j + 1 < NT; j += 2) {
    SBAR(); qkt(pB0, pB1, K_lds + SHM_K, qr, r32, hi);
    finishSM(pA0, pA1, alA, l_reg, pa0, pa1, pa2, pa3); SBAR();
    SLOAD(SO, KOFF(j + SDEPTH)); SBAR();
    pv_d0(o, vb0, pa0, pa1, pa2, pa3); WMASK(pB0, pB1, j); partialSM(pB0, pB1, m_reg, mnB, alB);
    __syncthreads(); SWAIT(); SWRITE(0, SE);
    RESC(alB); __syncthreads();
    SBAR(); qkt(pA0, pA1, K_lds, qr, r32, hi);
    finishSM(pB0, pB1, alB, l_reg, pa0, pa1, pa2, pa3); SBAR();
    if (SDEPTH == 1 || j + 3 < NT) SLOAD(SE, KOFF(j + 1 + SDEPTH)); SBAR();
    pv_d0(o, vb0 + (int)SHM_V, pa0, pa1, pa2, pa3); WMASK(pA0, pA1, j + 1); partialSM(pA0, pA1, m_reg, mnA, alA);
    __syncthreads(); SWAIT(); SWRITE(1, SO);
    RESC(alA); __syncthreads();
  }
  SBAR(); qkt(pB0, pB1, K_lds + SHM_K, qr, r32, hi);
  finishSM(pA0, pA1, alA, l_reg, pa0, pa1, pa2, pa3); SBAR();
  pv_d0(o, vb0, pa0, pa1, pa2, pa3); WMASK(pB0, pB1, NT - 1); partialSM(pB0, pB1, m_reg, mnB, alB);
  __syncthreads(); RESC(alB);
  finishSM(pB0, pB1, alB, l_reg, pa0, pa1, pa2, pa3); SBAR();
  pv_d0(o, vb0 + (int)SHM_V, pa0, pa1, pa2, pa3);
  if (hi == 0) li_l[r32] = l_reg; asm volatile("s_waitcnt lgkmcnt(0)" ::: "memory");
  float rli[16];
#pragma unroll
  for (int r = 0; r < 16; ++r) rli[r] = __builtin_amdgcn_rcpf(li_l[crow(r, hi)]);
  bf16* Ow = u.Ob + (long)(wid * 32) * LDO;
#pragma unroll
  for (int r = 0; r < 16; ++r) { const int orow = crow(r, hi);
#pragma unroll
    for (int d0 = 0; d0 < 4; ++d0) Ow[(long)orow * LDO + d0 * 32 + r32] = (bf16)f2bf(o[d0][r] * rli[r]); }
  __syncthreads();
#undef KOFF
#undef SLOAD
#undef SWRITE
#undef SWAIT
#undef RESC
#undef WMASK
}
#undef KSWZ
#undef SBAR
}

__device__ __forceinline__ void phase_attn(const Ctx& F, const bf16* QKV, const bf16* KP, const bf16* VP, bf16* O, bool ctx_out, const float* sink, const float* qnorm, const float* rcos, const float* rsin) {
    const int nunits = 256 + 256 + (ctx_out ? 16 : 0);
    for (int un = F.bid; un < nunits; un += F.G) {
        att::Unit u;
        int h, qb, isctx = 0;
        if (un < 256) { h = 8 + (un >> 5); qb = un & 31; }
        else if (un < 512) { h = (un - 256) >> 5; qb = un & 31; }
        else { h = un - 512; qb = 32; isctx = 1; }
        const int kvh = h < 8 ? (h >> 2) : 2 + ((h - 8) >> 2);
        const int row0 = qb * 256;
        u.Qb = QKV + (size_t)row0 * AW + h * HD; u.Kh = KP + kvh * HD; u.Vh = VP + kvh * HD; u.Ob = O + (size_t)row0 * D + h * HD;
        u.i0 = isctx ? -1 : row0; u.norm_q = h >= 8; u.has_sink = h < 8; u.sink = h < 8 ? sink[h] : 0.f;
        if (isctx) { u.NT = 4; u.lat0 = 0; u.windowed = 0; }
        else if (h >= 8) { u.NT = R / 64; u.lat0 = 0; u.windowed = 0; }
        else { const int l0 = row0 - 128 < 0 ? 0 : row0 - 128, l1 = row0 + 384 > S ? S : row0 + 384; u.lat0 = l0; u.NT = 4 + (l1 - l0) / 64; u.windowed = 1; }
        att::attn_unit(u, qnorm, rcos, rsin, (char*)F.lds, F.tid);
    }
}
namespace hconv {
using bf16x8 = __attribute__((ext_vector_type(8))) short;
using f32x16 = __attribute__((ext_vector_type(16))) float;
using u32x4  = __attribute__((ext_vector_type(4))) unsigned;
constexpr int RLEN = 8320, ROFF = 4160;
constexpr int ZPITCH = 144, ZBYTES = 128 * ZPITCH, RBYTES = RLEN * 2, CHBYTES = ZBYTES + RBYTES, ZERO_OFF = 4 * CHBYTES;
static_assert(ZERO_OFF + 128 <= LDS_BYTES - 256, "conv LDS map");
__device__ __forceinline__ int crow(int r, int hi) { return (r & 3) + 8 * (r >> 2) + 4 * hi; }

__device__ __forceinline__ void conv_wave(const LAS unsigned char* zl, const LAS unsigned char* rl, const LAS unsigned char* zero, int nh, int lane, f32x16 (&acc)[2][2]) {
    const int n = lane & 31, hi = lane >> 5;
#pragma unroll
    for (int a = 0; a < 2; ++a)
#pragma unroll
        for (int b = 0; b < 2; ++b) acc[a][b] = f32x16{};
    const int dlo = nh ? -63 : -64, dhi = nh ? 64 : 63;
    const LAS unsigned char* ap = rl + 2 * (8 * hi - 2 * n - 2 + ROFF) - 128 * dlo;
    const int zlane = ZPITCH * n + 16 * hi;
    for (int dl = dlo; dl <= dhi; ++dl, ap -= 128) {
        bf16x8 AE[4], AO[4];
#pragma unroll
        for (int kb = 0; kb < 4; ++kb) {
            const LAS unsigned* p = (const LAS unsigned*)(ap + 32 * kb);
            const unsigned d0 = p[0], d1 = p[1], d2 = p[2], d3 = p[3], d4 = p[4];
            u32x4 e = {d1, d2, d3, d4};
            u32x4 o = {__builtin_amdgcn_alignbit(d1, d0, 16), __builtin_amdgcn_alignbit(d2, d1, 16), __builtin_amdgcn_alignbit(d3, d2, 16), __builtin_amdgcn_alignbit(d4, d3, 16)};
            AE[kb] = *reinterpret_cast<bf16x8*>(&e); AO[kb] = *reinterpret_cast<bf16x8*>(&o);
        }
#pragma unroll
        for (int nt = 0; nt < 2; ++nt) {
            const int lo = 64 * nh + 32 * nt - dl;
            if (lo + 31 < 0 || lo > 127) continue;
            const int sb = lo + n; const bool ok = (unsigned)sb < 128u;
            const LAS unsigned char* bp = ok ? zl + ZPITCH * lo + zlane : zero;
#pragma unroll
            for (int kb = 0; kb < 4; ++kb) {
                const bf16x8 b = *(const LAS bf16x8*)(bp + 32 * kb);
                acc[nt][0] = __builtin_amdgcn_mfma_f32_32x32x16_bf16(AE[kb], b, acc[nt][0], 0, 0, 0);
                acc[nt][1] = __builtin_amdgcn_mfma_f32_32x32x16_bf16(AO[kb], b, acc[nt][1], 0, 0, 0);
            }
        }
    }
}
}

__device__ __forceinline__ void phase_longconv_mfma(const Ctx& F, const bf16* XV, bf16* ZC, const bf16* RG, const float* fpart, const float* skip) {
    using namespace hconv;
    const int chs = F.wave >> 1, nh = F.wave & 1, n = F.lane & 31, hi = F.lane >> 5;
    LAS unsigned char* zl = F.lds + chs * CHBYTES; LAS unsigned char* rl = zl + ZBYTES; LAS unsigned char* zero = F.lds + ZERO_OFF;
    if (F.tid < 32) ((LAS unsigned*)zero)[F.tid] = 0u;
    for (int grp = F.bid; grp < D / 4; grp += F.G) {
        const int c0 = grp * 4, c = c0 + chs;
        for (int q = F.tid; q < 4 * 1024; q += NTHREADS) { const int cc = q >> 10, qq = q & 1023;
            const v4u v = *(const v4u*)(XV + (size_t)(2 * D + c0 + cc) * R + qq * 8);
            *(LAS v4u*)(F.lds + cc * CHBYTES + (qq >> 3) * ZPITCH + (qq & 7) * 16) = v; }
        for (int q = F.tid; q < 4 * (RLEN / 8); q += NTHREADS) { const int cc = q / (RLEN / 8), qq = q % (RLEN / 8);
            *(LAS v4u*)(F.lds + cc * CHBYTES + ZBYTES + qq * 16) = *(const v4u*)(RG + (size_t)(c0 + cc) * RLEN + qq * 8); }
        float s0, s1;
        { const float a = F.lane < 16 ? fpart[c * 16 + F.lane] : 0.f, b = F.lane < 16 ? fpart[(D + c) * 16 + F.lane] : 0.f;
          s0 = 1.0f / sqrtf(wave_sum(a) + EPS); s1 = 1.0f / sqrtf(wave_sum(b) + EPS); }
        const float sk0 = skip[c], sk1 = skip[D + c];
        __syncthreads();
        f32x16 acc[2][2];
        conv_wave(zl, rl, zero, nh, F.lane, acc);
        __syncthreads();
#pragma unroll
        for (int nt = 0; nt < 2; ++nt) { const int tb = 64 * nh + 32 * nt + n;
#pragma unroll
            for (int g = 0; g < 4; ++g) { LAS v4u* zp = (LAS v4u*)(zl + ZPITCH * tb + 2 * (16 * g + 8 * hi));
                const v4u vv = *zp; const v4u xx = *(const v4u*)(XV + (size_t)c * R + 64 * tb + 16 * g + 8 * hi);
                v4u w;
#pragma unroll
                for (int q = 0; q < 4; ++q) { const float ye = acc[nt][0][4 * g + q], yo = acc[nt][1][4 * g + q];
                    const float ze = bf2f(xx[q] & 0xffffu) * (s0 * ye + bf2f(vv[q] & 0xffffu) * sk0), zo = bf2f(xx[q] >> 16) * (s0 * yo + bf2f(vv[q] >> 16) * sk0);
                    w[q] = pk2(ze, zo); }
                *zp = w; } }
        for (int q = F.tid; q < 4 * (RLEN / 8); q += NTHREADS) { const int cc = q / (RLEN / 8), qq = q % (RLEN / 8);
            *(LAS v4u*)(F.lds + cc * CHBYTES + ZBYTES + qq * 16) = *(const v4u*)(RG + (size_t)(D + c0 + cc) * RLEN + qq * 8); }
        __syncthreads();
        conv_wave(zl, rl, zero, nh, F.lane, acc);
#pragma unroll
        for (int nt = 0; nt < 2; ++nt) { const int tb = 64 * nh + 32 * nt + n;
#pragma unroll
            for (int g = 0; g < 4; ++g) { const v4u vv = *(const LAS v4u*)(zl + ZPITCH * tb + 2 * (16 * g + 8 * hi));
                const v4u xx = *(const v4u*)(XV + (size_t)(D + c) * R + 64 * tb + 16 * g + 8 * hi);
                v4u w;
#pragma unroll
                for (int q = 0; q < 4; ++q) { const float ye = acc[nt][0][4 * g + q], yo = acc[nt][1][4 * g + q];
                    const float ze = bf2f(xx[q] & 0xffffu) * (s1 * ye + bf2f(vv[q] & 0xffffu) * sk1), zo = bf2f(xx[q] >> 16) * (s1 * yo + bf2f(vv[q] >> 16) * sk1);
                    w[q] = pk2(ze, zo); }
                *(v4u*)(ZC + (size_t)c * R + 64 * tb + 16 * g + 8 * hi) = w; } }
        __syncthreads();
    }
}

__device__ __forceinline__ void phase_ctxconv(const Ctx& F, const bf16* XV, bf16* ZC, const float* FILTC, const float* fpartc, const float* skip) {
    LAS float* zs = (LAS float*)(F.lds + F.wave * 4096); LAS float* Tp = zs + 256;
    for (int c = F.gw; c < D; c += F.NGW) {
        const bf16* v = XV + (size_t)(2 * D + c) * R + S; const bf16* x1 = XV + (size_t)c * R + S; const bf16* x2 = XV + (size_t)(D + c) * R + S;
        const float s0 = 1.0f / sqrtf(fpartc[c] + EPS), s1 = 1.0f / sqrtf(fpartc[D + c] + EPS), sk0 = skip[c], sk1 = skip[D + c];
        float vv[4], acc[4], z2[4];
#pragma unroll
        for (int q = 0; q < 4; ++q) { vv[q] = bf2f(v[F.lane + 64 * q]); zs[F.lane + 64 * q] = vv[q]; }
#pragma unroll
        for (int q = 0; q < 8; ++q) { const int src = F.lane + 64 * q - 128; Tp[F.lane + 64 * q] = (unsigned)src < 256u ? FILTC[(size_t)c * C + src] : 0.f; }
        LDS_WAIT();
#pragma unroll
        for (int q = 0; q < 4; ++q) acc[q] = 0.f;
        for (int s = 0; s < C; ++s) { const float zv = zs[s];
#pragma unroll
            for (int q = 0; q < 4; ++q) acc[q] += zv * Tp[F.lane + 64 * q - s + 256]; }
#pragma unroll
        for (int q = 0; q < 4; ++q) z2[q] = bf2f(x1[F.lane + 64 * q]) * (s0 * acc[q] + vv[q] * sk0);
        LDS_WAIT();
#pragma unroll
        for (int q = 0; q < 4; ++q) zs[F.lane + 64 * q] = z2[q];
#pragma unroll
        for (int q = 0; q < 8; ++q) { const int src = F.lane + 64 * q - 128; Tp[F.lane + 64 * q] = (unsigned)src < 256u ? FILTC[(size_t)(D + c) * C + src] : 0.f; }
        LDS_WAIT();
#pragma unroll
        for (int q = 0; q < 4; ++q) acc[q] = 0.f;
        for (int s = 0; s < C; ++s) { const float zv = zs[s];
#pragma unroll
            for (int q = 0; q < 4; ++q) acc[q] += zv * Tp[F.lane + 64 * q - s + 256]; }
#pragma unroll
        for (int q = 0; q < 4; ++q) ZC[(size_t)c * R + S + F.lane + 64 * q] = (bf16)f2bf(bf2f(x2[F.lane + 64 * q]) * (s1 * acc[q] + z2[q] * sk1));
        LDS_WAIT();
    }
}
#ifndef RP_PRO
#define RP_PRO 1
#endif
#ifndef RP_FIL
#define RP_FIL 1
#endif
#ifndef RP_THIN
#define RP_THIN 1
#endif
#ifndef RP_ATT
#define RP_ATT 1
#endif
#ifndef RP_CONV
#define RP_CONV 1
#endif
#ifndef RP_GIN
#define RP_GIN 1
#endif
#ifndef RP_GUP
#define RP_GUP 1
#endif
#define REP(n) for (int rep_ = 0; rep_ < (n); ++rep_)
#define REPSYNC __syncthreads();
struct Args { const float* in[30]; float* out; unsigned char* ws; int ph_lo, ph_hi; };
constexpr int N_PHASES = 2 + 4 * 9 + 1;

__global__ void __launch_bounds__(NTHREADS, 2) fwd(Args args) {
    extern __shared__ __attribute__((aligned(16))) unsigned char lds_raw[];
    Ctx F;
    F.lds = (LAS unsigned char*)lds_raw;
    F.tid = threadIdx.x; F.lane = F.tid & 63; F.wave = __builtin_amdgcn_readfirstlane(F.tid >> 6);
    F.bid = blockIdx.x; F.G = gridDim.x; F.gw = F.bid * NWAVES + F.wave; F.NGW = F.G * NWAVES;
    unsigned char* ws = args.ws;
    volatile LAS unsigned* MISC = (volatile LAS unsigned*)(F.lds + MISC_OFF);
    if (F.tid < 32) MISC[F.tid] = 0u;
    __syncthreads();
    XcdBarrier bar; bar.bar = (unsigned*)(ws + WS_CTL) + CW_BAR; bar.x = 0; bar.st = nullptr;
#if MK_ONE_LAUNCH
    bar = xcd_barrier_post((unsigned*)(ws + WS_CTL) + CW_BAR, MISC + 8);
#endif
    const int lo = args.ph_lo, hi = args.ph_hi;
    int ph = 0;
#define PH_BEGIN if (ph >= lo && ph < hi) { int tid_ = threadIdx.x; asm volatile("" : "+v"(tid_)); F.tid = tid_; F.lane = tid_ & 63;
#if MK_ONE_LAUNCH
#define PH_END if (ph + 1 < hi) xcd_barrier(bar); } ++ph;
#else
#define PH_END } ++ph;
#endif
    const float* const* in = args.in;
    float* misc = (float*)(ws + WS_MISC);
    float* X = (float*)(ws + WS_X); bf16* H = (bf16*)(ws + WS_H); bf16* QKV = (bf16*)(ws + WS_QKV); bf16* KP = (bf16*)(ws + WS_KP); bf16* VP = (bf16*)(ws + WS_VP);
    bf16* O = (bf16*)(ws + WS_O); bf16* U = (bf16*)(ws + WS_U); bf16* UP = (bf16*)(ws + WS_UP); bf16* XV = (bf16*)(ws + WS_XV); bf16* ZC = (bf16*)(ws + WS_ZC);
    const float* rcos = misc + MO_RCOS; const float* rsin = misc + MO_RSIN;

    PH_BEGIN REP(RP_PRO) { phase_prologue(F, in, ws); REPSYNC } PH_END
    PH_BEGIN REP(RP_FIL) { phase_filters(F, in, ws); REPSYNC } PH_END

    for (int i = 0; i < DEPTH; ++i) {
        const int j = i >> 1; const bool is_attn = (i & 1) == 0, ctx_upd = i < 2, has_ctx = is_attn || ctx_upd;
        const int nrows1 = has_ctx ? R : S, nrows2 = ctx_upd ? R : S;
        const float* mod = misc + MO_MOD + i * NMODW; const float* modc = misc + MO_MODC + i * NMODW;
        PH_BEGIN REP(RP_THIN) { phase_norm_mod(F, X, H, nrows1, in[6] + i * D, mod, mod + D, modc, modc + D); REPSYNC } PH_END
        PH_BEGIN REP(RP_GIN) { const int N = is_attn ? AW : HW;
            pg8::Gemm g{H, is_attn ? (const bf16*)(ws + WS_WAIN) + (size_t)j * AW * D : (const bf16*)(ws + WS_WHIN) + (size_t)j * HW * D, nrows1, N, D};
            pg8::StaticOrder So; So.init(nrows1, N, F.G, F.bid);
            pg8::EpiBf16<0> E{is_attn ? QKV : UP, N, is_attn ? nullptr : in[14] + j * HW};
            pg8::gemm_phase<pg8::EpiBf16<0>, pg8::StaticOrder, PG8_ALIGN, PG8_SP2>(F.lds, g, So, E, F.tid); REPSYNC } PH_END
        if (is_attn) {
            PH_BEGIN REP(RP_THIN) { phase_kprep(F, QKV, KP, VP, in[12] + j * HD, rcos, rsin); REPSYNC } PH_END
            PH_BEGIN REP(RP_ATT) { phase_attn(F, QKV, KP, VP, O, ctx_upd, in[10] + j * 8, in[11] + j * HD, rcos, rsin); REPSYNC } PH_END
            ++ph;
        } else {
            PH_BEGIN REP(RP_THIN) { phase_shortconv(F, UP, XV, in[15] + (size_t)j * 3 * HW, in[16] + j * HW, nrows2); REPSYNC } PH_END
            PH_BEGIN REP(RP_CONV) { phase_longconv_mfma(F, XV, ZC, (const bf16*)(ws + WS_FILT) + (size_t)j * 4096 * 8320, misc + MO_FPART + j * 4096 * 16, in[24] + j * 2 * D);
                if (ctx_upd) { __syncthreads(); phase_ctxconv(F, XV, ZC, (const float*)(ws + WS_FILTC), misc + MO_FPARTC, in[24] + j * 2 * D); } REPSYNC } PH_END
            PH_BEGIN REP(RP_THIN) { phase_transpose_zc(F, ZC, O, nrows2); REPSYNC } PH_END
        }
        PH_BEGIN { pg8::Gemm g{O, is_attn ? (const bf16*)(ws + WS_WAOUT) + (size_t)j * D * D : (const bf16*)(ws + WS_WHOUT) + (size_t)j * D * D, nrows2, D, D};
            pg8::StaticOrder So; So.init(nrows2, D, F.G, F.bid);
            pg8::EpiResGate E{X, D, is_attn ? nullptr : in[26] + j * D, mod + 2 * D, modc + 2 * D, S / 256};
            pg8::gemm_phase<pg8::EpiResGate, pg8::StaticOrder, PG8_ALIGN, PG8_SP2>(F.lds, g, So, E, F.tid); } PH_END
        PH_BEGIN REP(RP_THIN) { phase_norm_mod(F, X, H, nrows2, in[7] + i * D, mod + 3 * D, mod + 4 * D, modc + 3 * D, modc + 4 * D); REPSYNC } PH_END
        PH_BEGIN REP(RP_GUP) { pg8::Gemm g{H, (const bf16*)(ws + WS_WM1) + (size_t)i * FF * D, nrows2, FF, D}; pg8::StaticOrder So; So.init(nrows2, FF, F.G, F.bid);
            pg8::EpiBf16<1> E{U, FF, nullptr};
            pg8::gemm_phase<pg8::EpiBf16<1>, pg8::StaticOrder, PG8_ALIGN, PG8_SP2>(F.lds, g, So, E, F.tid); REPSYNC } PH_END
        PH_BEGIN { pg8::Gemm g{U, (const bf16*)(ws + WS_WM2) + (size_t)i * D * FF, nrows2, D, FF}; pg8::StaticOrder So; So.init(nrows2, D, F.G, F.bid);
            pg8::EpiResGate E{X, D, nullptr, mod + 5 * D, modc + 5 * D, S / 256};
            pg8::gemm_phase<pg8::EpiResGate, pg8::StaticOrder, PG8_ALIGN, PG8_SP2>(F.lds, g, So, E, F.tid); } PH_END
    }
    PH_BEGIN REP(RP_THIN) { phase_final_norm(F, X, args.out, in[29]); REPSYNC } PH_END
#undef PH_BEGIN
#undef PH_END
}

extern "C" void kernel_launch(void* const* d_in, const int* in_sizes, int n_in, void* d_out, int out_size, void* d_ws, size_t ws_size, hipStream_t stream) {
    static int grid = 0;
    if (grid == 0) {
        if (n_in != 30 || out_size != S * D || ws_size < WS_END) { fprintf(stderr, "kernel_launch: unexpected shapes: n_in %d out %d ws %zu (need %zu)\n", n_in, out_size, ws_size, (size_t)WS_END); grid = -1; return; }
        int dev = 0, cus = 0, per_cu = 0;
        if (hipGetDevice(&dev) != hipSuccess || hipDeviceGetAttribute(&cus, hipDeviceAttributeMultiprocessorCount, dev) != hipSuccess) { grid = -1; return; }
        if (hipFuncSetAttribute((const void*)fwd, hipFuncAttributeMaxDynamicSharedMemorySize, LDS_BYTES) != hipSuccess) { fprintf(stderr, "kernel_launch: hipFuncSetAttribute failed\n"); grid = -1; return; }
        if (hipOccupancyMaxActiveBlocksPerMultiprocessor(&per_cu, (const void*)fwd, NTHREADS, LDS_BYTES) != hipSuccess || per_cu < 1)
            fprintf(stderr, "kernel_launch: occupancy query reports %d workgroups per CU\n", per_cu);
        (void)hipGetLastError();
        grid = cus;
    }
    if (grid < 0) return;
    (void)hipMemsetAsync((char*)d_ws + WS_CTL, 0, CTL_ZERO_BYTES, stream);
    Args a{};
    for (int i = 0; i < 30; ++i) a.in[i] = (const float*)d_in[i];
    a.out = (float*)d_out; a.ws = (unsigned char*)d_ws;
#if MK_ONE_LAUNCH
    a.ph_lo = 0; a.ph_hi = N_PHASES;
    hipLaunchKernelGGL(fwd, dim3(grid), dim3(NTHREADS), LDS_BYTES, stream, a);
#else
    for (int p = 0; p < N_PHASES; ++p) { a.ph_lo = p; a.ph_hi = p + 1; hipLaunchKernelGGL(fwd, dim3(grid), dim3(NTHREADS), LDS_BYTES, stream, a); }
#endif
    const hipError_t le = hipPeekAtLastError();
    if (le != hipSuccess) fprintf(stderr, "kernel_launch: launch failed: %s\n", hipGetErrorName(le));
}
```

Measured before the change: 6.345 ms.

## Split-K the context-row tile of residual GEMMs and vectorize thin conv/transpose phases

The out-projection and MLP down GEMMs now process only the latent rows as normal tiles. The single 256-row context tile is split along K into extra work units (4 for out-proj, 16 for down) that write fp32 partials to a new workspace buffer. The following norm phase reduces those partials, applies bias and gate, and updates the residual. This is meant to remove the tail where one context M-tile serialises a whole K loop. The change also rewrites the short-conv and ZC transpose phases with vector loads and stores, and stages the filter w3 weights in LDS with f32x4 reads. The cost is extra workspace, partial-sum traffic, and more complex scheduling logic.

```diff
diff --git a/kernel.hip b/kernel.hip
--- a/kernel.hip
+++ b/kernel.hip
@@ -14,17 +14,23 @@
 __host__ __device__ __forceinline__ void stage_rc(int b, int& R, int& C) { const int st = b / 1024, sb = b % 1024, swz = sb ^ (((sb >> 9) & 1) << 5); R = (st >> 1) * 16 + swz / 64; C = (st & 1) * 32 + (swz % 64) / 2; }
 __host__ __device__ __forceinline__ int perm32(int rho) { const int n = rho >> 4, i = rho & 15; return 8 * (i >> 2) + 4 * n + (i & 3); }
 
-struct Unit { int pm, pn; };
+struct Unit { int pm, pn; int ko, nt, split; };
 struct Gemm { const bf16_t* A; const bf16_t* Bt; int M, N, K; };
 
 struct StaticOrder {
-    int nM, nN, nwg, G, c;
-    __host__ __device__ void init(int M, int N, int G_, int c_) { nM = M / BM; nN = N / BM; nwg = nM * nN; G = G_; c = c_; }
+    int nM, nN, nwg, G, c, ntk;
+    int xpm, xks, xnt;
+    __host__ __device__ void init(int M, int N, int K, int G_, int c_) { nM = M / BM; nN = N / BM; nwg = nM * nN; G = G_; c = c_; ntk = K / BK; xpm = 0; xks = 0; xnt = 0; }
+    __host__ __device__ void extend(int pm, int ks) { xpm = pm; xks = ks; xnt = ntk / ks; }
     __host__ __device__ bool next(int i, Unit& u) const {
-        const long L = (long)i * G + c; if (L >= nwg) return false;
-        int wgid = (int)L; { const int q = nwg / NXCD, r = nwg % NXCD, xcd = wgid % NXCD, off = wgid / NXCD; wgid = (xcd < r ? xcd * (q + 1) : r * (q + 1) + (xcd - r) * q) + off; }
+        const long L = (long)i * G + c; if (L >= nwg + xks * nN) return false;
+        const bool ext = L >= nwg;
+        int wgid = ext ? 0 : (int)L; { const int q = nwg / NXCD, r = nwg % NXCD, xcd = wgid % NXCD, off = wgid / NXCD; wgid = (xcd < r ? xcd * (q + 1) : r * (q + 1) + (xcd - r) * q) + off; }
         const int nig = WGM * nN, gid = wgid / nig, fm = gid * WGM, gsz = (nM - fm) < WGM ? (nM - fm) : WGM;
-        u.pm = fm + ((wgid % nig) % gsz); u.pn = (wgid % nig) / gsz; return true;
+        const int pm_s = fm + ((wgid % nig) % gsz), pn_s = (wgid % nig) / gsz;
+        const int q = ext ? (int)(L - nwg) : 0, ks = q / nN;
+        u.pm = ext ? xpm : pm_s; u.pn = ext ? q - ks * nN : pn_s; u.ko = ext ? ks * xnt : 0; u.nt = ext ? xnt : ntk; u.split = ext ? 1 + ks : 0;
+        return true;
     }
     __device__ __forceinline__ void a_ready(const Unit&) const {}
     __device__ __forceinline__ void done(const Unit&) const {}
@@ -57,9 +63,22 @@
 };
 struct EpiResGate {
     static constexpr bool PERM = false, AFTER_DRAIN = false;
-    float* X; int ldc; const float* bias; const float* gate_lat; const float* gate_ctx; int ctx_pm;
+    float* X; int ldc; const float* bias; const float* gate_lat; const float* gate_ctx; int ctx_pm; float* P;
     __device__ __forceinline__ void operator()(const f32x4 (&acc)[2][2][4][2], const Unit& u, int wr, int wc, int fr, int fq) const {
-        const int row0 = u.pm * BM + wr * 64 + fr, col0 = u.pn * BM + wc * 32 + 4 * fq;
+        const int col0 = u.pn * BM + wc * 32 + 4 * fq;
+        if (u.split) {
+            float* base = P + ((size_t)(u.split - 1) * BM + wr * 64 + fr) * ldc + col0;
+#pragma unroll
+            for (int ai = 0; ai < 2; ++ai)
+#pragma unroll
+                for (int m = 0; m < 4; ++m) { float* rowp = base + (size_t)(ai * HALF + m * 16) * ldc;
+#pragma unroll
+                    for (int bj = 0; bj < 2; ++bj)
+#pragma unroll
+                        for (int n = 0; n < 2; ++n) *(f32x4*)(rowp + bj * HALF + n * 16) = acc[ai][bj][m][n]; }
+            return;
+        }
+        const int row0 = u.pm * BM + wr * 64 + fr;
         const float* gate = (u.pm >= ctx_pm) ? gate_ctx : gate_lat;
         f32x4 bv[2][2], gv[2][2];
 #pragma unroll
@@ -81,7 +100,7 @@
 template <class Epi, class Sched, bool ALIGN_EPI = false, bool SP2 = false>
 __device__ __forceinline__ void gemm_phase(PG8_LAS unsigned char* lds, const Gemm g, const Sched& S, const Epi& E, const int tid) {
     const int wid = __builtin_amdgcn_readfirstlane(tid >> 6), lane = tid & 63, wr = wid >> 2, wc = wid & 3, fr = lane & 15, fq = lane >> 4;
-    const int K = g.K, nt = K / BK;
+    const int K = g.K;
     unsigned voffA[2], voffB[2];
 #pragma unroll
     for (int i = 0; i < 2; ++i) { int R, C; stage_rc(tid * 16 + i * 8192, R, C); const int Rb = Epi::PERM ? ((R & ~31) + perm32(R & 31)) : R;
@@ -115,7 +134,7 @@
 #pragma unroll
                 for (int n = 0; n < 2; ++n) acc[a][b][m][n] = (f32x4){0.f, 0.f, 0.f, 0.f};
     bf16x8 At[4][2], B0[2][2], B1[2][2];
-    const char* cA = (const char*)g.A + (size_t)cur.pm * tstep; const char* cB = (const char*)g.Bt + (size_t)cur.pn * tstep;
+    const char* cA = (const char*)g.A + (size_t)cur.pm * tstep + (size_t)cur.ko * (BK * 2); const char* cB = (const char*)g.Bt + (size_t)cur.pn * tstep + (size_t)cur.ko * (BK * 2);
     S.a_ready(cur);
     if constexpr (SP2) {
         PG8_STAGE(PG8_SB(0, 0), cB, voffB); PG8_STAGE(PG8_SB(0, 1), cB + hstep, voffB); PG8_STAGE(PG8_SA(0, 0), cA, voffA); PG8_STAGE(PG8_SA(0, 1), cA + hstep, voffA);
@@ -132,7 +151,8 @@
     }
     for (;;) {
         const bool has_next = S.next(ui + 1, nxt);
-        const char* nA = has_next ? (const char*)g.A + (size_t)nxt.pm * tstep : cA; const char* nB = has_next ? (const char*)g.Bt + (size_t)nxt.pn * tstep : cB;
+        const char* nA = has_next ? (const char*)g.A + (size_t)nxt.pm * tstep + (size_t)nxt.ko * (BK * 2) : cA; const char* nB = has_next ? (const char*)g.Bt + (size_t)nxt.pn * tstep + (size_t)nxt.ko * (BK * 2) : cB;
+        const int nt = cur.nt;
         for (int t = 0; t < nt; t += 2) {
             const bool last = (t == nt - 2);
             const char* a1 = cA + (size_t)(t + 1) * kstep;
@@ -213,6 +233,7 @@
 constexpr float QSCALE = 0.08838834764831845f;
 constexpr float MIN_DECAY = -3.0701134573253944f, MAX_DECAY = -15.350567286626973f;
 constexpr int NWAVES = 8, NTHREADS = 512;
+constexpr int KS_OUT = 4, KS_DOWN = 16;
 
 constexpr size_t MiB = 1u << 20;
 constexpr size_t WS_CTL = 0, CTL_ZERO_BYTES = 1 * MiB;
@@ -236,7 +257,8 @@
 constexpr size_t WS_FILTC = WS_FILT + 256 * MiB;
 constexpr size_t WS_HID = WS_FILTC + 4 * MiB;
 constexpr size_t WS_MISC = WS_HID + 5 * MiB;
-constexpr size_t WS_END = WS_MISC + 2 * MiB;
+constexpr size_t WS_PART = WS_MISC + 2 * MiB;
+constexpr size_t WS_END = WS_PART + 32 * MiB;
 constexpr int MO_MOD = 0, MO_MODC = MO_MOD + 4 * NMODW, MO_RCOS = MO_MODC + 4 * NMODW, MO_RSIN = MO_RCOS + 128 * 32, MO_FPART = MO_RSIN + 128 * 32, MO_FPARTC = MO_FPART + 2 * 4096 * 16, MO_END = MO_FPARTC + 4096;
 static_assert((size_t)MO_END * 4 <= 2 * MiB, "misc");
 constexpr int CW_BAR = 4096;
@@ -439,17 +461,20 @@
         for (int k = 0; k < 16; ++k) { const f32x4 t = hp[k]; hr[4 * k] = t.x; hr[4 * k + 1] = t.y; hr[4 * k + 2] = t.z; hr[4 * k + 3] = t.w; }
         const float offs = fabsf((float)(i - n / 2)) * (2.0f / (float)n);
         float* dstc = (float*)(ws + WS_FILTC); bf16* dstr = (bf16*)(ws + WS_FILT) + (size_t)j * 4096 * 8320;
-        for (int o = 0; o < 64; ++o) {
-            const int od = g * 64 + o; const float* w3p = in[23] + (size_t)j * 64 * 4096 + od;
+        { LAS float* wt = (LAS float*)(F.lds + 4096);
+          for (int q = F.tid; q < 64 * 64; q += NTHREADS) { const int k = q >> 6, o = q & 63; wt[o * 64 + k] = in[23][(size_t)j * 64 * 4096 + (size_t)k * 4096 + g * 64 + o]; }
+          __syncthreads();
+          for (int o = 0; o < 64; ++o) {
+            const int od = g * 64 + o; const LAS f32x4* w4 = (const LAS f32x4*)(wt + o * 64);
             float a = 0.f;
 #pragma unroll
-            for (int k = 0; k < 64; ++k) a += hr[k] * w3p[(size_t)k * 4096];
+            for (int k = 0; k < 16; ++k) { const f32x4 w = w4[k]; a += hr[4 * k] * w.x + hr[4 * k + 1] * w.y + hr[4 * k + 2] * w.z + hr[4 * k + 3] * w.w; }
             const int d = od & (D - 1); const float delta = fabsf(MIN_DECAY + (float)d * ((MAX_DECAY - MIN_DECAY) / (float)(D - 1)));
             const float h = a * expf(-offs * delta);
             if (act) { if (isctx) dstc[(size_t)od * C + i] = h; else dstr[(size_t)od * 8320 + 8256 - i] = (bf16)f2bf(h); }
             const float ss = wave_sum(act ? h * h : 0.f);
             if (F.lane == 0) red[F.wave * 64 + o] = ss;
-        }
+          } }
         __syncthreads();
         if (F.tid < 64) { float s = 0.f;
 #pragma unroll
@@ -460,13 +485,23 @@
     }
 }
 
-__device__ __forceinline__ void phase_norm_mod(const Ctx& F, const float* X, bf16* H, int nrows, const float* g, const float* shL, const float* scL, const float* shC, const float* scC) {
+__device__ __forceinline__ void phase_norm_mod(const Ctx& F, float* X, bf16* H, int nrows, const float* g, const float* shL, const float* scL, const float* shC, const float* scC,
+                                               const float* P, int fn, const float* fgate, const float* fbias) {
     for (int r = F.gw; r < nrows; r += F.NGW) {
-        const f32x4* xr = (const f32x4*)(X + (size_t)r * D) + F.lane;
+        f32x4* xr = (f32x4*)(X + (size_t)r * D) + F.lane;
         const f32x4* sh = (const f32x4*)(r < S ? shL : shC) + F.lane; const f32x4* sc = (const f32x4*)(r < S ? scL : scC) + F.lane; const f32x4* g4 = (const f32x4*)g + F.lane;
         f32x4 v[8]; float ss = 0.f;
 #pragma unroll
-        for (int j = 0; j < 8; ++j) { v[j] = xr[64 * j]; ss += (v[j].x * v[j].x + v[j].y * v[j].y) + (v[j].z * v[j].z + v[j].w * v[j].w); }
+        for (int j = 0; j < 8; ++j) v[j] = xr[64 * j];
+        if (r >= S && fn > 0) {
+            const f32x4* fg = (const f32x4*)fgate + F.lane;
+#pragma unroll
+            for (int j = 0; j < 8; ++j) { f32x4 a = fbias ? ((const f32x4*)fbias)[F.lane + 64 * j] : (f32x4){0.f, 0.f, 0.f, 0.f};
+                for (int s = 0; s < fn; ++s) a += ((const f32x4*)(P + ((size_t)s * 256 + (r - S)) * D))[F.lane + 64 * j];
+                v[j] += fg[64 * j] * a; xr[64 * j] = v[j]; }
+        }
+#pragma unroll
+        for (int j = 0; j < 8; ++j) ss += (v[j].x * v[j].x + v[j].y * v[j].y) + (v[j].z * v[j].z + v[j].w * v[j].w);
         const float rstd = 1.0f / sqrtf(wave_sum(ss) * (1.0f / D) + EPS);
         v2u* o = (v2u*)(H + (size_t)r * D) + F.lane;
 #pragma unroll
@@ -561,18 +596,28 @@
 }
 
 __device__ __forceinline__ void phase_shortconv(const Ctx& F, const bf16* UP, bf16* XV, const float* cw, const float* cb, int nrows) {
-    LAS float* scr = (LAS float*)(F.lds + F.wave * 16896);
-    const int ntb = nrows / 64;
+    const int ntb = nrows / 64, tg = F.lane >> 3, cg = F.lane & 7;
     for (int it = F.gw; it < ntb * 96; it += F.NGW) {
-        const int tb = it / 96, cbk = it % 96, r0 = tb * 64, c0 = cbk * 64;
+        const int cbk = it / ntb, tb = it % ntb, r0 = tb * 64 + 8 * tg, c0 = cbk * 64 + 8 * cg;
         const int slo = tb < 128 ? 0 : S, shi = tb < 128 ? S : R;
-        const int c = c0 + F.lane; const float w0 = cw[c], w1 = cw[HW + c], w2 = cw[2 * HW + c], bb = cb[c];
-        float prev = (r0 - 1 >= slo) ? bf2f(UP[(size_t)(r0 - 1) * HW + c]) : 0.f; float cur = bf2f(UP[(size_t)r0 * HW + c]);
-        for (int t = 0; t < 64; ++t) { const int r = r0 + t; const float nxt = (r + 1 < shi) ? bf2f(UP[(size_t)(r + 1) * HW + c]) : 0.f;
-            scr[F.lane * 65 + t] = w0 * prev + w1 * cur + w2 * nxt + bb; prev = cur; cur = nxt; }
-        LDS_WAIT();
-        for (int cc = 0; cc < 64; ++cc) XV[(size_t)(c0 + cc) * R + r0 + F.lane] = (bf16)f2bf(scr[cc * 65 + F.lane]);
-        LDS_WAIT();
+        v4u raw[10];
+#pragma unroll
+        for (int k = 0; k < 10; ++k) { const int r = r0 - 1 + k; raw[k] = (r >= slo && r < shi) ? *(const v4u*)(UP + (size_t)r * HW + c0) : (v4u){0u, 0u, 0u, 0u}; }
+        const f32x4 w0a = *(const f32x4*)(cw + c0), w0b = *(const f32x4*)(cw + c0 + 4), w1a = *(const f32x4*)(cw + HW + c0), w1b = *(const f32x4*)(cw + HW + c0 + 4);
+        const f32x4 w2a = *(const f32x4*)(cw + 2 * HW + c0), w2b = *(const f32x4*)(cw + 2 * HW + c0 + 4), ba = *(const f32x4*)(cb + c0), bb = *(const f32x4*)(cb + c0 + 4);
+        const float w0[8] = {w0a.x, w0a.y, w0a.z, w0a.w, w0b.x, w0b.y, w0b.z, w0b.w}, w1[8] = {w1a.x, w1a.y, w1a.z, w1a.w, w1b.x, w1b.y, w1b.z, w1b.w};
+        const float w2[8] = {w2a.x, w2a.y, w2a.z, w2a.w, w2b.x, w2b.y, w2b.z, w2b.w}, bs[8] = {ba.x, ba.y, ba.z, ba.w, bb.x, bb.y, bb.z, bb.w};
+#pragma unroll
+        for (int cc = 0; cc < 8; ++cc) {
+            float x[10];
+#pragma unroll
+            for (int k = 0; k < 10; ++k) { const unsigned d = raw[k][cc >> 1]; x[k] = (cc & 1) ? bf2f(d >> 16) : bf2f(d & 0xffffu); }
+            float u[8];
+#pragma unroll
+            for (int j = 0; j < 8; ++j) u[j] = w0[cc] * x[j] + w1[cc] * x[j + 1] + w2[cc] * x[j + 2] + bs[cc];
+            v4u o; o.x = pk2(u[0], u[1]); o.y = pk2(u[2], u[3]); o.z = pk2(u[4], u[5]); o.w = pk2(u[6], u[7]);
+            *(v4u*)(XV + (size_t)(c0 + cc) * R + r0) = o;
+        }
     }
 }
 
@@ -612,13 +657,22 @@
     }
 }
 __device__ __forceinline__ void phase_transpose_zc(const Ctx& F, const bf16* ZC, bf16* O, int nrows) {
-    LAS float* scr = (LAS float*)(F.lds + F.wave * 16896);
+    LAS unsigned char* scr = F.lds + F.wave * 9216;
     const int ntb = nrows / 64;
     for (int it = F.gw; it < ntb * 32; it += F.NGW) {
-        const int tb = it / 32, cbk = it % 32, r0 = tb * 64, c0 = cbk * 64;
-        for (int cc = 0; cc < 64; ++cc) scr[cc * 65 + F.lane] = bf2f(ZC[(size_t)(c0 + cc) * R + r0 + F.lane]);
+        const int cbk = it / ntb, tb = it % ntb, r0 = tb * 64, c0 = cbk * 64;
+        v4u raw[8];
+#pragma unroll
+        for (int k = 0; k < 8; ++k) raw[k] = *(const v4u*)(ZC + (size_t)(c0 + F.lane) * R + r0 + 8 * k);
+#pragma unroll
+        for (int k = 0; k < 8; ++k)
+#pragma unroll
+            for (int e = 0; e < 4; ++e) { const unsigned d = raw[k][e]; const int t = 8 * k + 2 * e;
+                *(LAS bf16*)(scr + t * 144 + 2 * F.lane) = (bf16)(d & 0xffffu); *(LAS bf16*)(scr + (t + 1) * 144 + 2 * F.lane) = (bf16)(d >> 16); }
         LDS_WAIT();
-        for (int t = 0; t < 64; ++t) O[(size_t)(r0 + t) * D + c0 + F.lane] = (bf16)f2bf(scr[F.lane * 65 + t]);
+#pragma unroll
+        for (int k = 0; k < 8; ++k) { const int t = 8 * k + (F.lane >> 3), ch = (F.lane & 7) * 8;
+            *(v4u*)(O + (size_t)(r0 + t) * D + c0 + ch) = *(const LAS v4u*)(scr + t * 144 + 2 * ch); }
         LDS_WAIT();
     }
 }
@@ -1008,7 +1062,7 @@
     float* misc = (float*)(ws + WS_MISC);
     float* X = (float*)(ws + WS_X); bf16* H = (bf16*)(ws + WS_H); bf16* QKV = (bf16*)(ws + WS_QKV); bf16* KP = (bf16*)(ws + WS_KP); bf16* VP = (bf16*)(ws + WS_VP);
     bf16* O = (bf16*)(ws + WS_O); bf16* U = (bf16*)(ws + WS_U); bf16* UP = (bf16*)(ws + WS_UP); bf16* XV = (bf16*)(ws + WS_XV); bf16* ZC = (bf16*)(ws + WS_ZC);
-    const float* rcos = misc + MO_RCOS; const float* rsin = misc + MO_RSIN;
+    const float* rcos = misc + MO_RCOS; const float* rsin = misc + MO_RSIN; float* PART = (float*)(ws + WS_PART);
 
     PH_BEGIN REP(RP_PRO) { phase_prologue(F, in, ws); REPSYNC } PH_END
     PH_BEGIN REP(RP_FIL) { phase_filters(F, in, ws); REPSYNC } PH_END
@@ -1017,10 +1071,10 @@
         const int j = i >> 1; const bool is_attn = (i & 1) == 0, ctx_upd = i < 2, has_ctx = is_attn || ctx_upd;
         const int nrows1 = has_ctx ? R : S, nrows2 = ctx_upd ? R : S;
         const float* mod = misc + MO_MOD + i * NMODW; const float* modc = misc + MO_MODC + i * NMODW;
-        PH_BEGIN REP(RP_THIN) { phase_norm_mod(F, X, H, nrows1, in[6] + i * D, mod, mod + D, modc, modc + D); REPSYNC } PH_END
+        PH_BEGIN REP(RP_THIN) { phase_norm_mod(F, X, H, nrows1, in[6] + i * D, mod, mod + D, modc, modc + D, PART, (i == 1 || i == 2) ? KS_DOWN : 0, modc - NMODW + 5 * D, nullptr); REPSYNC } PH_END
         PH_BEGIN REP(RP_GIN) { const int N = is_attn ? AW : HW;
             pg8::Gemm g{H, is_attn ? (const bf16*)(ws + WS_WAIN) + (size_t)j * AW * D : (const bf16*)(ws + WS_WHIN) + (size_t)j * HW * D, nrows1, N, D};
-            pg8::StaticOrder So; So.init(nrows1, N, F.G, F.bid);
+            pg8::StaticOrder So; So.init(nrows1, N, D, F.G, F.bid);
             pg8::EpiBf16<0> E{is_attn ? QKV : UP, N, is_attn ? nullptr : in[14] + j * HW};
             pg8::gemm_phase<pg8::EpiBf16<0>, pg8::StaticOrder, PG8_ALIGN, PG8_SP2>(F.lds, g, So, E, F.tid); REPSYNC } PH_END
         if (is_attn) {
@@ -1033,16 +1087,16 @@
                 if (ctx_upd) { __syncthreads(); phase_ctxconv(F, XV, ZC, (const float*)(ws + WS_FILTC), misc + MO_FPARTC, in[24] + j * 2 * D); } REPSYNC } PH_END
             PH_BEGIN REP(RP_THIN) { phase_transpose_zc(F, ZC, O, nrows2); REPSYNC } PH_END
         }
-        PH_BEGIN { pg8::Gemm g{O, is_attn ? (const bf16*)(ws + WS_WAOUT) + (size_t)j * D * D : (const bf16*)(ws + WS_WHOUT) + (size_t)j * D * D, nrows2, D, D};
-            pg8::StaticOrder So; So.init(nrows2, D, F.G, F.bid);
-            pg8::EpiResGate E{X, D, is_attn ? nullptr : in[26] + j * D, mod + 2 * D, modc + 2 * D, S / 256};
+        PH_BEGIN { pg8::Gemm g{O, is_attn ? (const bf16*)(ws + WS_WAOUT) + (size_t)j * D * D : (const bf16*)(ws + WS_WHOUT) + (size_t)j * D * D, S, D, D};
+            pg8::StaticOrder So; So.init(S, D, D, F.G, F.bid); if (ctx_upd) So.extend(S / 256, KS_OUT);
+            pg8::EpiResGate E{X, D, is_attn ? nullptr : in[26] + j * D, mod + 2 * D, modc + 2 * D, S / 256, PART};
             pg8::gemm_phase<pg8::EpiResGate, pg8::StaticOrder, PG8_ALIGN, PG8_SP2>(F.lds, g, So, E, F.tid); } PH_END
-        PH_BEGIN REP(RP_THIN) { phase_norm_mod(F, X, H, nrows2, in[7] + i * D, mod + 3 * D, mod + 4 * D, modc + 3 * D, modc + 4 * D); REPSYNC } PH_END
-        PH_BEGIN REP(RP_GUP) { pg8::Gemm g{H, (const bf16*)(ws + WS_WM1) + (size_t)i * FF * D, nrows2, FF, D}; pg8::StaticOrder So; So.init(nrows2, FF, F.G, F.bid);
+        PH_BEGIN REP(RP_THIN) { phase_norm_mod(F, X, H, nrows2, in[7] + i * D, mod + 3 * D, mod + 4 * D, modc + 3 * D, modc + 4 * D, PART, ctx_upd ? KS_OUT : 0, modc + 2 * D, is_attn ? nullptr : in[26] + j * D); REPSYNC } PH_END
+        PH_BEGIN REP(RP_GUP) { pg8::Gemm g{H, (const bf16*)(ws + WS_WM1) + (size_t)i * FF * D, nrows2, FF, D}; pg8::StaticOrder So; So.init(nrows2, FF, D, F.G, F.bid);
             pg8::EpiBf16<1> E{U, FF, nullptr};
             pg8::gemm_phase<pg8::EpiBf16<1>, pg8::StaticOrder, PG8_ALIGN, PG8_SP2>(F.lds, g, So, E, F.tid); REPSYNC } PH_END
-        PH_BEGIN { pg8::Gemm g{U, (const bf16*)(ws + WS_WM2) + (size_t)i * D * FF, nrows2, D, FF}; pg8::StaticOrder So; So.init(nrows2, D, F.G, F.bid);
-            pg8::EpiResGate E{X, D, nullptr, mod + 5 * D, modc + 5 * D, S / 256};
+        PH_BEGIN { pg8::Gemm g{U, (const bf16*)(ws + WS_WM2) + (size_t)i * D * FF, S, D, FF}; pg8::StaticOrder So; So.init(S, D, FF, F.G, F.bid); if (ctx_upd) So.extend(S / 256, KS_DOWN);
+            pg8::EpiResGate E{X, D, nullptr, mod + 5 * D, modc + 5 * D, S / 256, PART};
             pg8::gemm_phase<pg8::EpiResGate, pg8::StaticOrder, PG8_ALIGN, PG8_SP2>(F.lds, g, So, E, F.tid); } PH_END
     }
     PH_BEGIN REP(RP_THIN) { phase_final_norm(F, X, args.out, in[29]); REPSYNC } PH_END
```

New measurement: 5.745 ms. -9.5%, faster.
